# Kernel tuning notes

Measured on AMD Instinct MI355X. Metric: run time of the kernel, lower is better.

The kernel has to match this reference:

```python
"""Two-layer bidirectional hybrid encoder trunk with post-norm DeepNorm residuals.

Each layer runs one combined input projection. Its output columns are partitioned between two
parallel head groups that read the same residual-stream input:
  group A: multi-head latent attention (low-rank q / kv compression with RMS-normed latents,
           decoupled rotary key shared by all heads), dense bidirectional, swept in 128-query blocks;
  group B: windowed grouped-query attention (|i - j| <= 128) with a learned per-head sink logit,
           full-head-dim rotary, computed on banded 128-blocks.
Each group output is RMS-normalised, the groups are concatenated and passed through one output
projection, then x <- LN(alpha * x + mixer(x)).
The channel mixer is a dense SwiGLU on even layers and a top-2-of-8 expert SwiGLU on odd layers,
then x <- LN(alpha * x + ffn(x)).

Input  x: (BATCH, SEQ, D_MODEL) float32.   Output: (BATCH, SEQ, D_MODEL).
"""
import jax
import jax.numpy as jnp
from jax import lax

D_MODEL = 2048
BATCH = 1
SEQ = 16384
DEPTH = 2

MLA_HEADS = D_MODEL // 256
MLA_NOPE_DIM = 128
MLA_ROPE_DIM = 64
MLA_V_DIM = 128
Q_LORA = D_MODEL // 4
KV_LORA = D_MODEL // 8
SWA_HEADS = D_MODEL // 256
SWA_KV_HEADS = SWA_HEADS // 4
SWA_HEAD_DIM = 128
WINDOW = 128
Q_BLOCK = 128
ROPE_THETA = 10000.0
MLA_OUT = MLA_HEADS * MLA_V_DIM
SWA_OUT = SWA_HEADS * SWA_HEAD_DIM
D_MIX = MLA_OUT + SWA_OUT
C_Q_END = Q_LORA
C_KV_END = C_Q_END + KV_LORA
K_PE_END = C_KV_END + MLA_ROPE_DIM
Q_S_END = K_PE_END + SWA_HEADS * SWA_HEAD_DIM
K_S_END = Q_S_END + SWA_KV_HEADS * SWA_HEAD_DIM
IN_COLS = K_S_END + SWA_KV_HEADS * SWA_HEAD_DIM
D_FF_DENSE = 5632
N_EXPERTS = 8
TOP_K = 2
D_FF_EXPERT = 7168
MOE_BLOCK = 512
N_DENSE = (DEPTH + 1) // 2
N_MOE = DEPTH // 2
ALPHA = (2 * DEPTH) ** 0.25
BETA = (8 * DEPTH) ** -0.25
LN_EPS = 1e-5
RMS_EPS = 1e-6
NEG_INF = -1e30


def layer_norm(x, g, b):
    xf = x.astype(jnp.float32)
    mu = jnp.mean(xf, axis=-1, keepdims=True)
    var = jnp.mean(jnp.square(xf - mu), axis=-1, keepdims=True)
    y = (xf - mu) * lax.rsqrt(var + LN_EPS) * g.astype(jnp.float32) + b.astype(jnp.float32)
    return y.astype(x.dtype)


def rms_norm(x, g):
    xf = x.astype(jnp.float32)
    y = xf * lax.rsqrt(jnp.mean(jnp.square(xf), axis=-1, keepdims=True) + RMS_EPS) * g.astype(jnp.float32)
    return y.astype(x.dtype)


def rope_tables(seq, dim):
    inv_freq = ROPE_THETA ** (-jnp.arange(0, dim, 2, dtype=jnp.float32) / dim)
    ang = jnp.arange(seq, dtype=jnp.float32)[:, None] * inv_freq[None, :]
    return jnp.cos(ang), jnp.sin(ang)


def apply_rope(t, cos, sin):
    tf = t.astype(jnp.float32)
    t1, t2 = jnp.split(tf, 2, axis=-1)
    c = cos[None, :, None, :]
    s = sin[None, :, None, :]
    return jnp.concatenate([t1 * c - t2 * s, t2 * c + t1 * s], axis=-1).astype(t.dtype)


def mla_attention(q_nope, q_pe, k_nope, k_pe, v):
    B, S, H, _ = q_nope.shape
    nb = S // Q_BLOCK
    scale = (MLA_NOPE_DIM + MLA_ROPE_DIM) ** -0.5
    qn = q_nope.reshape(B, nb, Q_BLOCK, H, MLA_NOPE_DIM).transpose(1, 0, 2, 3, 4)
    qp = q_pe.reshape(B, nb, Q_BLOCK, H, MLA_ROPE_DIM).transpose(1, 0, 2, 3, 4)

    def one_block(args):
        qn_b, qp_b = args
        s = (jnp.einsum('bqhd,bkhd->bhqk', qn_b, k_nope, preferred_element_type=jnp.float32)
             + jnp.einsum('bqhr,bkr->bhqk', qp_b, k_pe, preferred_element_type=jnp.float32)) * scale
        p = jax.nn.softmax(s, axis=-1).astype(v.dtype)
        return jnp.einsum('bhqk,bkhv->bqhv', p, v)

    o = lax.map(one_block, (qn, qp))
    return o.transpose(1, 0, 2, 3, 4).reshape(B, S, H, MLA_V_DIM)


def windowed_sink_gqa(q, k, v, sink):
    B, S, Hq, D = q.shape
    Hkv = k.shape[2]
    G = Hq // Hkv
    nb = S // Q_BLOCK
    qb = q.reshape(B, nb, Q_BLOCK, Hkv, G, D)
    pad = ((0, 0), (Q_BLOCK, Q_BLOCK), (0, 0), (0, 0))
    kp = jnp.pad(k, pad).reshape(B, nb + 2, Q_BLOCK, Hkv, D)
    vp = jnp.pad(v, pad).reshape(B, nb + 2, Q_BLOCK, Hkv, D)
    kb = jnp.concatenate([kp[:, :-2], kp[:, 1:-1], kp[:, 2:]], axis=2)
    vb = jnp.concatenate([vp[:, :-2], vp[:, 1:-1], vp[:, 2:]], axis=2)
    blk = jnp.arange(nb)[:, None] * Q_BLOCK
    qpos = blk + jnp.arange(Q_BLOCK)[None, :]
    kpos = blk - Q_BLOCK + jnp.arange(3 * Q_BLOCK)[None, :]
    mask = ((jnp.abs(qpos[:, :, None] - kpos[:, None, :]) <= WINDOW)
            & (kpos[:, None, :] >= 0) & (kpos[:, None, :] < S))
    s = jnp.einsum('bnqhgd,bnkhd->bnhgqk', qb, kb, preferred_element_type=jnp.float32) * (D ** -0.5)
    s = jnp.where(mask[None, :, None, None, :, :], s, NEG_INF)
    sink_f = sink.astype(jnp.float32).reshape(Hkv, G)[None, None, :, :, None, None]
    m = jnp.maximum(jnp.max(s, axis=-1, keepdims=True), sink_f)
    e = jnp.exp(s - m)
    p = (e / (jnp.sum(e, axis=-1, keepdims=True) + jnp.exp(sink_f - m))).astype(v.dtype)
    o = jnp.einsum('bnhgqk,bnkhd->bnqhgd', p, vb)
    return o.reshape(B, S, Hq, D)


def token_mixer(x, w_in, g_cq, w_qb, g_ckv, w_kvb, sink, g_out_mla, g_out_swa, w_out,
                cos_m, sin_m, cos_s, sin_s):
    B, S, _ = x.shape
    proj = x @ w_in
    c_q, c_kv, k_pe, q_s, k_s, v_s = jnp.split(
        proj, [C_Q_END, C_KV_END, K_PE_END, Q_S_END, K_S_END], axis=-1)
    q = (rms_norm(c_q, g_cq) @ w_qb).reshape(B, S, MLA_HEADS, MLA_NOPE_DIM + MLA_ROPE_DIM)
    q_nope = q[..., :MLA_NOPE_DIM]
    q_pe = apply_rope(q[..., MLA_NOPE_DIM:], cos_m, sin_m)
    kv = (rms_norm(c_kv, g_ckv) @ w_kvb).reshape(B, S, MLA_HEADS, MLA_NOPE_DIM + MLA_V_DIM)
    k_nope = kv[..., :MLA_NOPE_DIM]
    v_m = kv[..., MLA_NOPE_DIM:]
    k_pe = apply_rope(k_pe[:, :, None, :], cos_m, sin_m)[:, :, 0, :]
    o_mla = mla_attention(q_nope, q_pe, k_nope, k_pe, v_m).reshape(B, S, MLA_OUT)
    q_s = apply_rope(q_s.reshape(B, S, SWA_HEADS, SWA_HEAD_DIM), cos_s, sin_s)
    k_s = apply_rope(k_s.reshape(B, S, SWA_KV_HEADS, SWA_HEAD_DIM), cos_s, sin_s)
    v_s = v_s.reshape(B, S, SWA_KV_HEADS, SWA_HEAD_DIM)
    o_swa = windowed_sink_gqa(q_s, k_s, v_s, sink).reshape(B, S, SWA_OUT)
    merged = jnp.concatenate([rms_norm(o_mla, g_out_mla), rms_norm(o_swa, g_out_swa)], axis=-1)
    return merged @ w_out


def swiglu(x, wg, wu, wd):
    return (jax.nn.silu(x @ wg) * (x @ wu)) @ wd


def moe_swiglu(x, w_router, wg, wu, wd):
    B, S, D = x.shape
    N = B * S
    NK = N * TOP_K
    xf = x.reshape(N, D)
    logits = (xf @ w_router).astype(jnp.float32)
    top_l, top_e = lax.top_k(logits, TOP_K)
    gates = jax.nn.softmax(top_l, axis=-1).astype(x.dtype)
    flat_e = top_e.reshape(-1)
    flat_tok = jnp.repeat(jnp.arange(N, dtype=jnp.int32), TOP_K)
    flat_g = gates.reshape(-1)
    order = jnp.argsort(flat_e)
    se, stok, sg = flat_e[order], flat_tok[order], flat_g[order]
    counts = jnp.bincount(flat_e, length=N_EXPERTS)
    offs = jnp.cumsum(counts) - counts
    padded = (counts + MOE_BLOCK - 1) // MOE_BLOCK * MOE_BLOCK
    pad_end = jnp.cumsum(padded)
    pad_offs = pad_end - padded
    dest = pad_offs[se] + jnp.arange(NK, dtype=jnp.int32) - offs[se]
    cap = -(-NK // MOE_BLOCK) * MOE_BLOCK + N_EXPERTS * MOE_BLOCK
    n_blk = cap // MOE_BLOCK
    tok_buf = jnp.zeros((cap,), jnp.int32).at[dest].set(stok)
    gate_buf = jnp.zeros((cap,), x.dtype).at[dest].set(sg)
    blk_e = jnp.minimum(jnp.searchsorted(pad_end, jnp.arange(n_blk) * MOE_BLOCK, side='right'),
                        N_EXPERTS - 1).astype(jnp.int32)
    xs = xf[tok_buf].reshape(n_blk, MOE_BLOCK, D)

    def expert_block(args):
        xb, e = args
        return (jax.nn.silu(xb @ wg[e]) * (xb @ wu[e])) @ wd[e]

    ys = lax.map(expert_block, (xs, blk_e)).reshape(cap, D)
    out = jnp.zeros((N, D), x.dtype).at[tok_buf].add(ys * gate_buf[:, None])
    return out.reshape(B, S, D)


def setup_inputs(seed: int = 0) -> dict:
    key = jax.random.key(seed)
    ks = jax.random.split(key, 24)

    def nrm(k, shape, scale):
        return jax.random.normal(k, shape, jnp.float32) * scale

    def gain(k, shape):
        return 1.0 + 0.02 * jax.random.normal(k, shape, jnp.float32)

    x = jax.random.normal(ks[0], (BATCH, SEQ, D_MODEL), jnp.float32)
    v_cols = SWA_KV_HEADS * SWA_HEAD_DIM
    in_scale = jnp.concatenate([jnp.ones((IN_COLS - v_cols,), jnp.float32),
                                jnp.full((v_cols,), BETA, jnp.float32)])
    w_in = nrm(ks[1], (DEPTH, D_MODEL, IN_COLS), D_MODEL ** -0.5) * in_scale
    g_cq = gain(ks[2], (DEPTH, Q_LORA))
    w_qb = nrm(ks[3], (DEPTH, Q_LORA, MLA_HEADS * (MLA_NOPE_DIM + MLA_ROPE_DIM)), Q_LORA ** -0.5)
    g_ckv = gain(ks[4], (DEPTH, KV_LORA))
    kv_scale = jnp.tile(jnp.concatenate([jnp.ones((MLA_NOPE_DIM,), jnp.float32),
                                         jnp.full((MLA_V_DIM,), BETA, jnp.float32)]), MLA_HEADS)
    w_kvb = nrm(ks[5], (DEPTH, KV_LORA, MLA_HEADS * (MLA_NOPE_DIM + MLA_V_DIM)), KV_LORA ** -0.5) * kv_scale
    sink = nrm(ks[6], (DEPTH, SWA_HEADS), 0.5)
    g_out_mla = gain(ks[7], (DEPTH, MLA_OUT))
    g_out_swa = gain(ks[8], (DEPTH, SWA_OUT))
    w_out = nrm(ks[9], (DEPTH, D_MIX, D_MODEL), D_MIX ** -0.5 * BETA)
    ln1_g = gain(ks[10], (DEPTH, D_MODEL))
    ln1_b = nrm(ks[11], (DEPTH, D_MODEL), 0.02)
    dense_wg = nrm(ks[12], (N_DENSE, D_MODEL, D_FF_DENSE), D_MODEL ** -0.5 * BETA)
    dense_wu = nrm(ks[13], (N_DENSE, D_MODEL, D_FF_DENSE), D_MODEL ** -0.5 * BETA)
    dense_wd = nrm(ks[14], (N_DENSE, D_FF_DENSE, D_MODEL), D_FF_DENSE ** -0.5 * BETA)
    router_w = nrm(ks[15], (N_MOE, D_MODEL, N_EXPERTS), D_MODEL ** -0.5)
    moe_wg = nrm(ks[16], (N_MOE, N_EXPERTS, D_MODEL, D_FF_EXPERT), D_MODEL ** -0.5 * BETA)
    moe_wu = nrm(ks[17], (N_MOE, N_EXPERTS, D_MODEL, D_FF_EXPERT), D_MODEL ** -0.5 * BETA)
    moe_wd = nrm(ks[18], (N_MOE, N_EXPERTS, D_FF_EXPERT, D_MODEL), D_FF_EXPERT ** -0.5 * BETA)
    ln2_g = gain(ks[19], (DEPTH, D_MODEL))
    ln2_b = nrm(ks[20], (DEPTH, D_MODEL), 0.02)
    return {'x': x, 'w_in': w_in, 'g_cq': g_cq, 'w_qb': w_qb, 'g_ckv': g_ckv, 'w_kvb': w_kvb,
            'sink': sink, 'g_out_mla': g_out_mla, 'g_out_swa': g_out_swa, 'w_out': w_out,
            'ln1_g': ln1_g, 'ln1_b': ln1_b, 'dense_wg': dense_wg, 'dense_wu': dense_wu,
            'dense_wd': dense_wd, 'router_w': router_w, 'moe_wg': moe_wg, 'moe_wu': moe_wu,
            'moe_wd': moe_wd, 'ln2_g': ln2_g, 'ln2_b': ln2_b}


def reference(x, w_in, g_cq, w_qb, g_ckv, w_kvb, sink, g_out_mla, g_out_swa, w_out,
              ln1_g, ln1_b, dense_wg, dense_wu, dense_wd, router_w, moe_wg, moe_wu, moe_wd,
              ln2_g, ln2_b):
    S = x.shape[1]
    cos_m, sin_m = rope_tables(S, MLA_ROPE_DIM)
    cos_s, sin_s = rope_tables(S, SWA_HEAD_DIM)
    for l in range(DEPTH):
        mix = token_mixer(x, w_in[l], g_cq[l], w_qb[l], g_ckv[l], w_kvb[l], sink[l],
                          g_out_mla[l], g_out_swa[l], w_out[l], cos_m, sin_m, cos_s, sin_s)
        x = layer_norm(ALPHA * x + mix, ln1_g[l], ln1_b[l])
        j = l // 2
        if l % 2 == 0:
            ffn = swiglu(x, dense_wg[j], dense_wu[j], dense_wd[j])
        else:
            ffn = moe_swiglu(x, router_w[j], moe_wg[j], moe_wu[j], moe_wd[j])
        x = layer_norm(ALPHA * x + ffn, ln2_g[l], ln2_b[l])
    return x
```

## Files before the change

### kernel.hip

```cpp
#include <hip/hip_runtime.h>
#include <cstdio>
#include <cstdint>

#define LAS __attribute__((address_space(3)))
#define GAS __attribute__((address_space(1)))
typedef unsigned short bf16_t;
typedef short bf16x8 __attribute__((ext_vector_type(8)));
typedef short s16x4 __attribute__((ext_vector_type(4)));
typedef float f32x4 __attribute__((ext_vector_type(4)));
typedef float f32x16 __attribute__((ext_vector_type(16)));
typedef unsigned u32x4 __attribute__((ext_vector_type(4)));
typedef unsigned u32x2 __attribute__((ext_vector_type(2)));

constexpr int S = 16384, D = 2048, DEPTH = 2;
constexpr int IN_COLS = 2368, IN_PAD = 2560, QCOLS = 1536, KVCOLS = 2048, QLORA = 512, KVLORA = 256;
constexpr int FF = 5632, FFE = 7168, NE = 8;
constexpr int MOE_ROWS = 34816;
constexpr float ALPHA = 1.41421356237309515f, LN_EPS = 1e-5f, RMS_EPS = 1e-6f;
constexpr float SCALE_MLA = 0.07216878364870322f, SCALE_SWA = 0.08838834764831845f;

__device__ __forceinline__ unsigned cvt_pk_bf16(float lo, float hi) { unsigned r; asm volatile("v_cvt_pk_bf16_f32 %0, %1, %2" : "=v"(r) : "v"(lo), "v"(hi)); return r; }

__device__ __forceinline__ unsigned pk_fp8x4(float a, float b, float c, float d) { int w = 0; w = __builtin_amdgcn_cvt_pk_fp8_f32(a, b, w, false); w = __builtin_amdgcn_cvt_pk_fp8_f32(c, d, w, true); return (unsigned)w; }
typedef int v6i32 __attribute__((ext_vector_type(6)));
typedef unsigned u32x6 __attribute__((ext_vector_type(6)));
__device__ __forceinline__ u32x6 mx6_block(const f32x16 lo, const f32x16 hi, unsigned& sb) {
    float am = 0.f;
#pragma unroll
    for (int i = 0; i < 16; ++i) am = fmaxf(am, fmaxf(fabsf(lo[i]), fabsf(hi[i])));
    const unsigned bits = __float_as_uint(am);
    int e = (int)((bits >> 23) & 255u) - 126 - (((bits & 0x7fffffu) <= 0x700000u) ? 3 : 2);
    e = e < -120 ? -120 : e;
    const float scale = __uint_as_float((unsigned)(e + 127) << 23);
    sb = (unsigned)(e + 127) * 0x01010101u;
    u32x6 q;
    asm("v_cvt_scalef32_2xpk16_fp6_f32 %0, %1, %2, %3" : "=&v"(q) : "v"(lo), "v"(hi), "v"(scale));
    return q;
}
constexpr float X8_SCALE = 4.f, W8UP_SCALE = 64.f, W8DN_SCALE = 128.f, H8_SCALE = 16.f;
__device__ __forceinline__ int tid_opaque() { int t = threadIdx.x; asm volatile("" : "+v"(t)); return t; }

constexpr size_t MiB = 1u << 20;
constexpr size_t WS_CTL = 0, CTL_ZERO_BYTES = 1 * MiB;
constexpr size_t WS_COSM = 1 * MiB, WS_SINM = 3 * MiB, WS_COSS = 5 * MiB, WS_SINS = 9 * MiB;
constexpr size_t WS_PARTQ = 13 * MiB, WS_PARTKV = 14 * MiB, WS_PARTO = 15 * MiB;
constexpr size_t WS_SEL = 16 * MiB, WS_GATE = WS_SEL + 128 * 1024, WS_DEST = WS_GATE + 128 * 1024, WS_WGCNT = WS_DEST + 128 * 1024, WS_MOEMETA = WS_WGCNT + 32 * 1024, WS_ST1 = WS_MOEMETA + 4096, WS_ST2 = WS_ST1 + 128 * 1024;
constexpr size_t WS_W = 17 * MiB;
constexpr size_t SZ_WIN = (size_t)IN_PAD * D * 2, SZ_WQ = (size_t)QCOLS * QLORA * 2, SZ_WKV = (size_t)KVCOLS * KVLORA * 2, SZ_WOUT = (size_t)D * D * 2;
constexpr size_t WS_WIN = WS_W, WS_WQ = WS_WIN + 2 * SZ_WIN, WS_WKV = WS_WQ + 2 * SZ_WQ, WS_WOUT = WS_WKV + 2 * SZ_WKV;
constexpr size_t WS_WGU = WS_WOUT + 2 * SZ_WOUT, WS_WD = WS_WGU + (size_t)2 * FF * D, WS_WMGU = WS_WD + (size_t)D * FF;
constexpr size_t WS_WMD = WS_WMGU + (size_t)NE * 2 * FFE * D, WS_XA = WS_WMD + (size_t)NE * D * FFE;
constexpr size_t WS_XB = WS_XA + (size_t)S * D * 4, WS_X8 = WS_XB + (size_t)S * D * 2, WS_SCR = WS_X8 + (size_t)S * D;
constexpr size_t WS_CQ = WS_SCR, WS_CKV = WS_CQ + (size_t)S * 512 * 2, WS_KPE = WS_CKV + (size_t)S * 256 * 2, WS_QS = WS_KPE + (size_t)S * 64 * 2;
constexpr size_t WS_KS = WS_QS + (size_t)S * 1024 * 2, WS_VS = WS_KS + (size_t)S * 256 * 2, WS_Q = WS_VS + (size_t)S * 256 * 2, WS_KV = WS_Q + (size_t)S * QCOLS * 2;
constexpr size_t WS_OBUF = WS_KV + (size_t)S * KVCOLS * 2, WS_ATT_END = WS_OBUF + (size_t)S * D * 2;
constexpr size_t WS_XS = WS_SCR, WS_H = WS_XS + (size_t)MOE_ROWS * D * 2, WS_END0 = WS_H + (size_t)MOE_ROWS * FFE, WS_END = WS_END0 > WS_ATT_END ? WS_END0 : WS_ATT_END;
constexpr size_t WS_YP = (WS_END + 255) / 256 * 256, WS_END2 = WS_YP + (size_t)7 * 128 * 65536 * 2;
constexpr size_t WS_VT = (WS_END2 + 255) / 256 * 256, WS_END3 = WS_VT + (size_t)8 * 128 * S;
constexpr size_t WS_TAILMAP = WS_CTL + 512 * 1024;
static_assert(WS_H + (size_t)S * FF <= WS_END, "scratch union");
static_assert(WS_WIN % 256 == 0 && WS_XA % 256 == 0 && WS_H % 256 == 0 && WS_Q % 256 == 0, "alignment");
constexpr int CW_TMO = 0, CW_BAR = 4096;

#define XB_TMO      128
#define XB_XCNT(j)  (256  + 64 * (j))
#define XB_XSUB(j)  (1280 + 64 * (j))
#define XB_XGEN(j)  (2304 + 64 * (j))
#define XB_TOP      3328
#define XB_TOPGEN   3392
#define XCD_BAR_WORDS 3456
#define XB_SPIN_CAP (1u << 18)
__device__ __forceinline__ unsigned xb_ld(unsigned* p)              { return __hip_atomic_load(p, __ATOMIC_RELAXED, __HIP_MEMORY_SCOPE_AGENT); }
__device__ __forceinline__ unsigned xb_add(unsigned* p, unsigned v) { return __hip_atomic_fetch_add(p, v, __ATOMIC_RELAXED, __HIP_MEMORY_SCOPE_AGENT); }
__device__ __forceinline__ unsigned xb_xcc_id() { return (unsigned)__builtin_amdgcn_s_getreg((3 << 11) | 20) & 0xFu; }
#define XB_SPIN(cond, bar) do { unsigned _sp = 0; while (cond) { __builtin_amdgcn_s_sleep(1); \
    if ((++_sp & 255u) == 0u) { if (xb_ld(&(bar)[XB_TMO])) break; if (_sp > XB_SPIN_CAP) { atomicAdd(&(bar)[XB_TMO], 1u); break; } } } } while (0)
struct XcdBarrier { unsigned* bar; unsigned x; volatile LAS unsigned* st; };
__device__ __forceinline__ XcdBarrier xcd_barrier_post(unsigned* bar, volatile LAS unsigned* st) {
    XcdBarrier b; b.bar = bar; b.x = xb_xcc_id(); b.st = st;
    if (threadIdx.x == 0) (void)xb_add(&bar[XB_XCNT(b.x)], 1u);
    return b;
}
__device__ __forceinline__ void xcd_barrier_complete(unsigned* bar, unsigned x, unsigned& nloc, unsigned& nx) {
    const unsigned G = gridDim.x * gridDim.y * gridDim.z;
    unsigned sum, cnt, mine, sp = 0u;
    for (;;) {
        sum = 0u; cnt = 0u; mine = 0u;
#pragma unroll
        for (unsigned j = 0; j < 16; ++j) { const unsigned c = xb_ld(&bar[XB_XCNT(j)]); sum += c; cnt += (c > 0u) ? 1u : 0u; mine = (j == x) ? c : mine; }
        if (sum == G) break;
        __builtin_amdgcn_s_sleep(1);
        if ((++sp & 255u) == 0u) { if (xb_ld(&bar[XB_TMO])) break; if (sp > XB_SPIN_CAP) { atomicAdd(&bar[XB_TMO], 1u); break; } }
    }
    nloc = mine > 0u ? mine : 1u; nx = cnt > 0u ? cnt : 1u;
}
__device__ __forceinline__ void xcd_barrier(const XcdBarrier& b) {
    asm volatile("s_waitcnt vmcnt(0)" ::: "memory");
    __syncthreads();
    if (threadIdx.x == 0) {
        unsigned* bar = b.bar;
        __builtin_amdgcn_s_waitcnt(0);
        unsigned nloc = b.st[0], nx = b.st[1];
        if (nloc == 0u) { xcd_barrier_complete(bar, b.x, nloc, nx); b.st[0] = nloc; b.st[1] = nx; }
        const unsigned old = xb_add(&bar[XB_XSUB(b.x)], 1u);
        const unsigned gen = old / nloc;
        if (old + 1u == (gen + 1u) * nloc) {
            __builtin_amdgcn_fence(__ATOMIC_RELEASE, "agent");
            asm volatile("s_waitcnt vmcnt(0)" ::: "memory");
            const unsigned og = xb_add(&bar[XB_TOP], 1u);
            const unsigned tg = og / nx;
            if (og + 1u == (tg + 1u) * nx) xb_add(&bar[XB_TOPGEN], 1u);
            else XB_SPIN(xb_ld(&bar[XB_TOPGEN]) == tg, bar);
            __builtin_amdgcn_fence(__ATOMIC_ACQUIRE, "agent");
            xb_add(&bar[XB_XGEN(b.x)], 1u);
            asm volatile("s_waitcnt vmcnt(0)" ::: "memory");
        } else {
            XB_SPIN(xb_ld(&bar[XB_XGEN(b.x)]) == gen, bar);
            __builtin_amdgcn_fence(__ATOMIC_ACQUIRE, "agent");
            asm volatile("s_waitcnt vmcnt(0)" ::: "memory");
        }
    }
    __syncthreads();
}

namespace pg8 {
constexpr int BM = 256, BK = 64, HALF = 128, HTB = HALF * BK * 2, STAGE_BYTES = 8 * HTB, NXCD = 8, WGM = 8;
__host__ __device__ __forceinline__ int lds_byte(int r, int c) { const int st = (r >> 4) * 2 + (c >> 5), rr = r & 15, cc = c & 31, ob = rr * 64 + cc * 2; return st * 1024 + (ob ^ (((ob >> 9) & 1) << 5)); }
__host__ __device__ __forceinline__ void stage_rc(int b, int& R, int& C) { const int st = b / 1024, sb = b % 1024, swz = sb ^ (((sb >> 9) & 1) << 5); R = (st >> 1) * 16 + swz / 64; C = (st & 1) * 32 + (swz % 64) / 2; }
__host__ __device__ __forceinline__ int perm32(int rho) { const int n = rho >> 4, i = rho & 15; return 8 * (i >> 2) + 4 * n + (i & 3); }
struct Unit { int pm, pn, aux, kx; };
struct Gemm { const bf16_t* A; const bf16_t* Bt; int K; };
struct StaticOrder {
    static constexpr bool KSPLIT = false;
    int nM, nN, nwg, G, c;
    __device__ void init(int M, int N, int G_, int c_) { nM = M / BM; nN = N / BM; nwg = nM * nN; G = G_; c = c_; }
    __device__ bool next(int i, Unit& u) const {
        const long L = (long)i * G + c; if (L >= nwg) return false;
        int wgid = (int)L; { const int q = nwg / NXCD, r = nwg % NXCD, xcd = wgid % NXCD, off = wgid / NXCD; wgid = (xcd < r ? xcd * (q + 1) : r * (q + 1) + (xcd - r) * q) + off; }
        const int nig = WGM * nN, gid = wgid / nig, fm = gid * WGM, gsz = (nM - fm) < WGM ? (nM - fm) : WGM;
        u.pm = fm + ((wgid % nig) % gsz); u.pn = (wgid % nig) / gsz; u.aux = u.pn; return true;
    }
};
struct MoeOrder {
    static constexpr bool KSPLIT = false;
    int pb[9], NT, G, c, nwg;
    __device__ __forceinline__ bool next(int i, Unit& u) const { return at((long)i * G + c, u); }
    __device__ __forceinline__ bool at(long L, Unit& u) const {
        if (L >= nwg) return false;
        int wgid = (int)L; { const int q = nwg / NXCD, r = nwg % NXCD, xcd = wgid % NXCD, off = wgid / NXCD; wgid = (xcd < r ? xcd * (q + 1) : r * (q + 1) + (xcd - r) * q) + off; }
        int e = 0;
#pragma unroll
        for (int k = 1; k < 8; ++k) e += (wgid >= pb[k] * NT) ? 1 : 0;
        int pbe = pb[0], pbn = pb[1];
#pragma unroll
        for (int k = 1; k < 8; ++k) { if (e == k) { pbe = pb[k]; pbn = pb[k + 1]; } }
        const int l = wgid - pbe * NT, Pe = pbn - pbe;
        const int nig = WGM * NT, gid = l / nig, fm = gid * WGM, gsz = (Pe - fm) < WGM ? (Pe - fm) : WGM;
        u.pm = pbe + fm + ((l % nig) % gsz); const int pn = (l % nig) / gsz; u.pn = e * NT + pn; u.aux = pn; return true;
    }
};

struct TableOrder {
    static constexpr bool KSPLIT = false;
    const LAS int* tab; int n;
    __device__ __forceinline__ bool next(int i, Unit& u) const {
        if (i >= n) return false;
        u.pm = __builtin_amdgcn_readfirstlane(tab[4 * i]); u.pn = __builtin_amdgcn_readfirstlane(tab[4 * i + 1]); u.aux = __builtin_amdgcn_readfirstlane(tab[4 * i + 2]); return true;
    }
};
struct TableOrderK {
    static constexpr bool KSPLIT = true;
    const LAS int* tab; int n;
    __device__ __forceinline__ bool next(int i, Unit& u) const {
        if (i >= n) return false;
        u.pm = __builtin_amdgcn_readfirstlane(tab[4 * i]); u.pn = __builtin_amdgcn_readfirstlane(tab[4 * i + 1]); u.aux = __builtin_amdgcn_readfirstlane(tab[4 * i + 2]); u.kx = __builtin_amdgcn_readfirstlane(tab[4 * i + 3]); return true;
    }
};
typedef int v8i32 __attribute__((ext_vector_type(8)));
template <class Epi, class Sched, bool ALIGN_EPI, bool SP2, int FMT = 0>
__device__ __forceinline__ void gemm_phase(LAS unsigned char* lds, const Gemm g, const Sched& S, const Epi& E) {
    const int tid = tid_opaque(), wid = __builtin_amdgcn_readfirstlane(tid >> 6), lane = tid & 63, wr = wid >> 2, wc = wid & 3, fr = lane & 15, fq = lane >> 4;
    constexpr bool F8 = (FMT != 0);
    const int K = g.K, RB = F8 ? K : 2 * K, nt = RB / 128;
    unsigned voffA, voffB;
    { int R, C; stage_rc(tid * 16, R, C); const int Rb = Epi::PERM ? ((R & ~31) + perm32(R & 31)) : R; voffA = (unsigned)(R * RB + C * 2); voffB = (unsigned)(Rb * RB + C * 2); }
    const size_t rstep = (size_t)64 * RB;
    const size_t kstep = (size_t)(BK * 2);
    const size_t hstep = (size_t)HALF * RB;
    const size_t tstep = 2 * hstep;
    const unsigned ldsw = (unsigned)wid * 1024u;
    const int aoff = lds_byte(wr * 64 + fr, fq * 8), boff = lds_byte(wc * 32 + fr, fq * 8);
#define PG8_SA(b, h) (((b) * 2 + (h)) * HTB)
#define PG8_SB(b, h) ((4 + (b) * 2 + (h)) * HTB)
#define PG8_STAGE(bufoff, gbase, voff) do { _Pragma("unroll") for (int _i = 0; _i < 2; ++_i) \
        __builtin_amdgcn_global_load_lds((const unsigned*)((const char*)(gbase) + _i * rstep + (voff)), (LAS unsigned*)(lds + (bufoff) + ldsw + _i * 8192), 16, 0, 0); } while (0)
#define PG8_LDA(dst, b, h) do { _Pragma("unroll") for (int m = 0; m < 4; ++m) _Pragma("unroll") for (int k = 0; k < 2; ++k) dst[m][k] = *(const LAS bf16x8*)(lds + PG8_SA(b, h) + aoff + m * 2048 + k * 1024); } while (0)
#define PG8_LDB(dst, b, h) do { _Pragma("unroll") for (int n = 0; n < 2; ++n) _Pragma("unroll") for (int k = 0; k < 2; ++k) dst[n][k] = *(const LAS bf16x8*)(lds + PG8_SB(b, h) + boff + n * 2048 + k * 1024); } while (0)
#define PG8_CAT(x) __builtin_shufflevector(__builtin_bit_cast(u32x4, x[0]), __builtin_bit_cast(u32x4, x[1]), 0, 1, 2, 3, 4, 5, 6, 7)
#define PG8_D6(x) __builtin_bit_cast(v6i32, __builtin_shufflevector(__builtin_bit_cast(u32x4, x[0]), __builtin_bit_cast(u32x4, x[1]), 0, 1, 2, 3, 4, 5))
#define PG8_S6(x) ((int)__builtin_bit_cast(u32x4, x[1])[2])
#define PG8_MMA(ai, bj, At, Bt) do { __builtin_amdgcn_s_setprio(1); if constexpr (FMT == 1) { _Pragma("unroll") for (int m = 0; m < 4; ++m) _Pragma("unroll") for (int n = 0; n < 2; ++n) \
        asm volatile("v_mfma_f32_16x16x128_f8f6f4 %0, %1, %2, %0" : "+v"(acc[ai][bj][m][n]) : "v"(__builtin_bit_cast(v8i32, PG8_CAT(Bt[n]))), "v"(__builtin_bit_cast(v8i32, PG8_CAT(At[m])))); } \
        else if constexpr (FMT == 2) { _Pragma("unroll") for (int m = 0; m < 4; ++m) _Pragma("unroll") for (int n = 0; n < 2; ++n) \
        acc[ai][bj][m][n] = __builtin_amdgcn_mfma_scale_f32_16x16x128_f8f6f4(__builtin_bit_cast(v8i32, PG8_CAT(Bt[n])), __builtin_bit_cast(v8i32, PG8_CAT(At[m])), acc[ai][bj][m][n], 2, 2, 0, PG8_S6(Bt[n]), 0, PG8_S6(At[m])); } \
        else { _Pragma("unroll") for (int m = 0; m < 4; ++m) _Pragma("unroll") for (int n = 0; n < 2; ++n) _Pragma("unroll") for (int k = 0; k < 2; ++k) \
        acc[ai][bj][m][n] = __builtin_amdgcn_mfma_f32_16x16x32_bf16(Bt[n][k], At[m][k], acc[ai][bj][m][n], 0, 0, 0); } __builtin_amdgcn_s_setprio(0); } while (0)
#define PG8_WAIT_V(n) asm volatile("s_waitcnt vmcnt(" #n ")" ::: "memory")
#define PG8_WAIT_L(n) asm volatile("s_waitcnt lgkmcnt(" #n ")" ::: "memory")
#define PG8_BAR __builtin_amdgcn_s_barrier()
#define PG8_SCHED __builtin_amdgcn_sched_barrier(0)
    Unit cur, nxt; int ui = 0;
    if (!S.next(0, cur)) return;
    constexpr bool KS = Sched::KSPLIT;
    auto k_off = [&](const Unit& u) -> size_t { if constexpr (KS) { if (u.kx) return (size_t)((u.kx >> 8) & 255) * (size_t)(nt / (u.kx >> 16)) * 128; } return 0; };
    auto k_cnt = [&](const Unit& u) -> int { if constexpr (KS) { if (u.kx) return nt / (u.kx >> 16); } return nt; };
    int ntc = k_cnt(cur);
    f32x4 acc[2][2][4][2];
#pragma unroll
    for (int a = 0; a < 2; ++a)
#pragma unroll
        for (int b = 0; b < 2; ++b)
#pragma unroll
            for (int m = 0; m < 4; ++m)
#pragma unroll
                for (int n = 0; n < 2; ++n) acc[a][b][m][n] = (f32x4){0.f, 0.f, 0.f, 0.f};
    bf16x8 At[4][2], B0[2][2], B1[2][2];
    const char* cA = (const char*)g.A + (size_t)cur.pm * tstep + k_off(cur); const char* cB = (const char*)g.Bt + (size_t)cur.pn * tstep + k_off(cur);
    if constexpr (SP2) {
        PG8_STAGE(PG8_SB(0, 0), cB, voffB); PG8_STAGE(PG8_SB(0, 1), cB + hstep, voffB); PG8_STAGE(PG8_SA(0, 0), cA, voffA); PG8_STAGE(PG8_SA(0, 1), cA + hstep, voffA);
        if (wr == 1) PG8_BAR;
        PG8_WAIT_V(2); PG8_BAR;
        PG8_STAGE(PG8_SB(1, 0), cB + kstep, voffB); PG8_STAGE(PG8_SA(1, 0), cA + kstep, voffA); PG8_STAGE(PG8_SB(1, 1), cB + hstep + kstep, voffB);
        PG8_WAIT_V(6); PG8_BAR;
    } else {
        PG8_STAGE(PG8_SB(0, 0), cB, voffB); PG8_STAGE(PG8_SA(0, 0), cA, voffA); PG8_STAGE(PG8_SB(0, 1), cB + hstep, voffB); PG8_STAGE(PG8_SA(0, 1), cA + hstep, voffA);
        if (wr == 1) PG8_BAR;
        PG8_WAIT_V(4); PG8_BAR;
        PG8_STAGE(PG8_SB(1, 0), cB + kstep, voffB); PG8_STAGE(PG8_SA(1, 0), cA + kstep, voffA); PG8_STAGE(PG8_SB(1, 1), cB + hstep + kstep, voffB);
        PG8_WAIT_V(6); PG8_BAR;
    }
    for (;;) {
        const bool has_next = S.next(ui + 1, nxt);
        const char* nA = has_next ? (const char*)g.A + (size_t)nxt.pm * tstep + k_off(nxt) : cA; const char* nB = has_next ? (const char*)g.Bt + (size_t)nxt.pn * tstep + k_off(nxt) : cB;
        for (int t = 0; t < ntc; t += 2) {
            if constexpr (Epi::MID_T >= 0) { if (t == Epi::MID_T) { const int l2 = tid_opaque() & 63; E.mid(acc, cur, wr, wc, l2 & 15, l2 >> 4); } }
            const bool last = (t == ntc - 2);
            const char* a1 = cA + (size_t)(t + 1) * kstep;
            const char* a2 = last ? nA : cA + (size_t)(t + 2) * kstep; const char* b2 = last ? nB : cB + (size_t)(t + 2) * kstep;
            const char* a3 = a2 + kstep; const char* b3 = b2 + kstep;
            if constexpr (SP2) {
            PG8_LDB(B0, 0, 0); PG8_LDB(B1, 0, 1); PG8_SCHED; PG8_LDA(At, 0, 0); PG8_STAGE(PG8_SA(1, 1), a1 + hstep, voffA);
            PG8_WAIT_V(8); PG8_WAIT_L(0); PG8_BAR; PG8_MMA(0, 0, At, B0); PG8_MMA(0, 1, At, B1); PG8_BAR; PG8_SCHED;
            PG8_LDA(At, 0, 1); PG8_STAGE(PG8_SB(0, 0), b2, voffB); PG8_STAGE(PG8_SB(0, 1), b2 + hstep, voffB); PG8_STAGE(PG8_SA(0, 0), a2, voffA);
            PG8_WAIT_V(8); PG8_WAIT_L(0); PG8_BAR; PG8_MMA(1, 0, At, B0); PG8_MMA(1, 1, At, B1); PG8_BAR; PG8_SCHED;
            PG8_LDB(B0, 1, 0); PG8_LDB(B1, 1, 1); PG8_SCHED; PG8_LDA(At, 1, 0); PG8_STAGE(PG8_SA(0, 1), a2 + hstep, voffA);
            PG8_WAIT_V(8); PG8_WAIT_L(0); PG8_BAR; PG8_MMA(0, 0, At, B0); PG8_MMA(0, 1, At, B1); PG8_BAR; PG8_SCHED;
            PG8_LDA(At, 1, 1); PG8_STAGE(PG8_SB(1, 0), b3, voffB); PG8_STAGE(PG8_SB(1, 1), b3 + hstep, voffB); PG8_STAGE(PG8_SA(1, 0), a3, voffA);
            PG8_WAIT_V(8); PG8_WAIT_L(0); PG8_BAR; PG8_MMA(1, 0, At, B0); PG8_MMA(1, 1, At, B1); PG8_BAR; PG8_SCHED;
            } else {
            PG8_LDB(B0, 0, 0); PG8_SCHED; PG8_LDA(At, 0, 0); PG8_STAGE(PG8_SA(1, 1), a1 + hstep, voffA);
            PG8_WAIT_L(8); PG8_BAR; PG8_WAIT_L(0); PG8_MMA(0, 0, At, B0); PG8_BAR; PG8_SCHED;
            PG8_LDB(B1, 0, 1); PG8_STAGE(PG8_SB(0, 0), b2, voffB);
            PG8_BAR; PG8_WAIT_L(0); PG8_MMA(0, 1, At, B1); PG8_BAR;
            PG8_LDA(At, 0, 1); PG8_STAGE(PG8_SA(0, 0), a2, voffA);
            PG8_BAR; PG8_WAIT_L(0); PG8_MMA(1, 0, At, B0); PG8_BAR; PG8_SCHED;
            PG8_STAGE(PG8_SB(0, 1), b2 + hstep, voffB);
            PG8_WAIT_V(6); PG8_BAR; PG8_MMA(1, 1, At, B1); PG8_BAR;
            PG8_LDB(B0, 1, 0); PG8_SCHED; PG8_LDA(At, 1, 0); PG8_STAGE(PG8_SA(0, 1), a2 + hstep, voffA);
            PG8_WAIT_L(8); PG8_BAR; PG8_WAIT_L(0); PG8_MMA(0, 0, At, B0); PG8_BAR; PG8_SCHED;
            PG8_LDB(B1, 1, 1); PG8_STAGE(PG8_SB(1, 0), b3, voffB);
            PG8_BAR; PG8_WAIT_L(0); PG8_MMA(0, 1, At, B1); PG8_BAR;
            PG8_LDA(At, 1, 1); PG8_STAGE(PG8_SA(1, 0), a3, voffA);
            PG8_BAR; PG8_WAIT_L(0); PG8_MMA(1, 0, At, B0); PG8_BAR; PG8_SCHED;
            PG8_STAGE(PG8_SB(1, 1), b3 + hstep, voffB);
            PG8_WAIT_V(6); PG8_BAR; PG8_MMA(1, 1, At, B1); PG8_BAR;
            }
        }
        if constexpr (ALIGN_EPI) { if (wr == 0) PG8_BAR; }
        if constexpr (F8) asm volatile("s_nop 15\n\ts_nop 15" ::: "memory");
        { const int l2 = tid_opaque() & 63; E(acc, cur, wr, wc, l2 & 15, l2 >> 4); }
        if (!has_next) break;
#pragma unroll
        for (int a = 0; a < 2; ++a)
#pragma unroll
            for (int b = 0; b < 2; ++b)
#pragma unroll
                for (int m = 0; m < 4; ++m)
#pragma unroll
                    for (int n = 0; n < 2; ++n) acc[a][b][m][n] = (f32x4){0.f, 0.f, 0.f, 0.f};
        cur = nxt; cA = nA; cB = nB; ++ui; ntc = k_cnt(cur);
        if constexpr (ALIGN_EPI) { if (wr == 1) PG8_BAR; }
    }
    PG8_WAIT_V(0);
    if constexpr (!ALIGN_EPI) { if (wr == 0) PG8_BAR; }
    PG8_BAR;
#undef PG8_SA
#undef PG8_SB
#undef PG8_STAGE
#undef PG8_LDA
#undef PG8_LDB
#undef PG8_MMA
#undef PG8_CAT
#undef PG8_D6
#undef PG8_S6
#undef PG8_WAIT_V
#undef PG8_WAIT_L
#undef PG8_BAR
#undef PG8_SCHED
}

__device__ __forceinline__ u32x4 pack8(const f32x4 a, const f32x4 b) { u32x4 w; w.x = cvt_pk_bf16(a[0], a[1]); w.y = cvt_pk_bf16(a[2], a[3]); w.z = cvt_pk_bf16(b[0], b[1]); w.w = cvt_pk_bf16(b[2], b[3]); return w; }
__device__ __forceinline__ u32x2 pack4(const f32x4 a) { u32x2 w; w.x = cvt_pk_bf16(a[0], a[1]); w.y = cvt_pk_bf16(a[2], a[3]); return w; }

constexpr int RM_BITS = 4;
template <int B = RM_BITS>
__device__ __forceinline__ f32x4 rmant(const f32x4 v) {
    f32x4 r;
#pragma unroll
    for (int i = 0; i < 4; ++i) r[i] = __uint_as_float((__float_as_uint(v[i]) + (1u << (22 - B))) & ~((1u << (23 - B)) - 1u));
    return r;
}

struct EpiInProj {
    static constexpr int MID_T = -1;
    static constexpr bool PERM = true;
    bf16_t *cq, *ckv, *kpe, *qs, *ks, *vs; float *partq, *partkv; const float *cosm, *sinm, *coss, *sins;
    __device__ __forceinline__ void operator()(const f32x4 (&acc)[2][2][4][2], const Unit& u, int wr, int wc, int fr, int fq) const {
        const int row0 = u.pm * BM + wr * 64 + fr;
#pragma unroll
        for (int bj = 0; bj < 2; ++bj) {
            const int tc0 = u.aux * BM + bj * HALF + wc * 32 + fq * 8;
            if (tc0 < 768) {
                bf16_t* base; float* part; int ld, col, ps;
                if (tc0 < 512) { base = cq; ld = 512; col = tc0; part = partq; ps = 16; } else { base = ckv; ld = 256; col = tc0 - 512; part = partkv; ps = 8; }
#pragma unroll
                for (int ai = 0; ai < 2; ++ai)
#pragma unroll
                    for (int m = 0; m < 4; ++m) { const int row = row0 + ai * HALF + m * 16; const f32x4 v0 = acc[ai][bj][m][0], v1 = acc[ai][bj][m][1];
                        *(u32x4*)(base + (size_t)row * ld + col) = pack8(v0, v1);
                        float ss = (v0[0] * v0[0] + v0[1] * v0[1]) + (v0[2] * v0[2] + v0[3] * v0[3]) + (v1[0] * v1[0] + v1[1] * v1[1]) + (v1[2] * v1[2] + v1[3] * v1[3]);
                        ss += __shfl_xor(ss, 16); ss += __shfl_xor(ss, 32);
                        if (fq == 0) part[(size_t)row * ps + (col >> 5)] = ss; }
            } else if (tc0 < 2112) {
                bf16_t* base; const float *ct, *st; int ld, col, half, tw, g;
                if (tc0 < 832) { g = (tc0 - 768) >> 3; base = kpe; ld = 64; col = 4 * g; half = 32; ct = cosm; st = sinm; tw = 32; }
                else if (tc0 < 1856) { const int j = tc0 - 832; g = (j & 127) >> 3; base = qs; ld = 1024; col = (j >> 7) * 128 + 4 * g; half = 64; ct = coss; st = sins; tw = 64; }
                else { const int j = tc0 - 1856; g = (j & 127) >> 3; base = ks; ld = 256; col = (j >> 7) * 128 + 4 * g; half = 64; ct = coss; st = sins; tw = 64; }
#pragma unroll
                for (int ai = 0; ai < 2; ++ai)
#pragma unroll
                    for (int m = 0; m < 4; ++m) { const int row = row0 + ai * HALF + m * 16; const f32x4 x1 = acc[ai][bj][m][0], x2 = acc[ai][bj][m][1];
                        const f32x4 c = *(const f32x4*)(ct + (size_t)row * tw + 4 * g), s = *(const f32x4*)(st + (size_t)row * tw + 4 * g);
                        const f32x4 o1 = x1 * c - x2 * s, o2 = x2 * c + x1 * s;
                        if (tc0 < 832) { unsigned char* kp = (unsigned char*)kpe + (size_t)row * 64 + col;
                            *(unsigned*)kp = pk_fp8x4(o1[0], o1[1], o1[2], o1[3]); *(unsigned*)(kp + 32) = pk_fp8x4(o2[0], o2[1], o2[2], o2[3]); }
                        else { *(u32x2*)(base + (size_t)row * ld + col) = pack4(o1); *(u32x2*)(base + (size_t)row * ld + col + half) = pack4(o2); } }
            } else if (tc0 < 2368) {
                const int col = tc0 - 2112;
#pragma unroll
                for (int ai = 0; ai < 2; ++ai)
#pragma unroll
                    for (int m = 0; m < 4; ++m) { const int row = row0 + ai * HALF + m * 16; *(u32x4*)(vs + (size_t)row * 256 + col) = pack8(acc[ai][bj][m][0], acc[ai][bj][m][1]); }
            }
        }
    }
};
struct EpiQ {
    static constexpr int MID_T = -1;
    static constexpr bool PERM = true;
    bf16_t* q; const float *partq, *cosm, *sinm;
    __device__ __forceinline__ void operator()(const f32x4 (&acc)[2][2][4][2], const Unit& u, int wr, int wc, int fr, int fq) const {
        const int row0 = u.pm * BM + wr * 64 + fr;
        float rs[2][4];
#pragma unroll
        for (int ai = 0; ai < 2; ++ai)
#pragma unroll
            for (int m = 0; m < 4; ++m) { const f32x4* p = (const f32x4*)(partq + (size_t)(row0 + ai * HALF + m * 16) * 16); const f32x4 s = (p[0] + p[1]) + (p[2] + p[3]);
                rs[ai][m] = 1.0f / sqrtf(((s[0] + s[1]) + (s[2] + s[3])) * (1.0f / 512.0f) + RMS_EPS); }
#pragma unroll
        for (int bj = 0; bj < 2; ++bj) {
            const int tc0 = u.aux * BM + bj * HALF + wc * 32 + fq * 8, head = tc0 / 192, j = tc0 - head * 192;
            if (j < 128) {
#pragma unroll
                for (int ai = 0; ai < 2; ++ai)
#pragma unroll
                    for (int m = 0; m < 4; ++m) { const int row = row0 + ai * HALF + m * 16; *(u32x4*)(q + (size_t)row * QCOLS + tc0) = pack8(rmant(acc[ai][bj][m][0] * rs[ai][m]), rmant(acc[ai][bj][m][1] * rs[ai][m])); }
            } else {
                const int g = (j - 128) >> 3, col = head * 192 + 128 + 4 * g;
#pragma unroll
                for (int ai = 0; ai < 2; ++ai)
#pragma unroll
                    for (int m = 0; m < 4; ++m) { const int row = row0 + ai * HALF + m * 16; const f32x4 x1 = acc[ai][bj][m][0] * rs[ai][m], x2 = acc[ai][bj][m][1] * rs[ai][m];
                        const f32x4 c = *(const f32x4*)(cosm + (size_t)row * 32 + 4 * g), s = *(const f32x4*)(sinm + (size_t)row * 32 + 4 * g);
                        const f32x4 r1 = x1 * c - x2 * s, r2 = x2 * c + x1 * s; unsigned char* q8 = (unsigned char*)(q + (size_t)row * QCOLS + head * 192 + 128) + 4 * g;
                        *(unsigned*)q8 = pk_fp8x4(r1[0], r1[1], r1[2], r1[3]); *(unsigned*)(q8 + 32) = pk_fp8x4(r2[0], r2[1], r2[2], r2[3]); }
            }
        }
    }
};
struct EpiKV {
    static constexpr int MID_T = -1;
    static constexpr bool PERM = true;
    bf16_t* kv; const float* partkv; unsigned char* vt;
    __device__ __forceinline__ void operator()(const f32x4 (&acc)[2][2][4][2], const Unit& u, int wr, int wc, int fr, int fq) const {
        const int row0 = u.pm * BM + wr * 64 + fr;
#pragma unroll
        for (int ai = 0; ai < 2; ++ai)
#pragma unroll
            for (int m = 0; m < 4; ++m) { const int row = row0 + ai * HALF + m * 16; const f32x4* p = (const f32x4*)(partkv + (size_t)row * 8); const f32x4 s = p[0] + p[1];
                const float rs = 1.0f / sqrtf(((s[0] + s[1]) + (s[2] + s[3])) * (1.0f / 256.0f) + RMS_EPS);
                { const int col = u.aux * BM + wc * 32 + fq * 8; *(u32x4*)(kv + (size_t)row * KVCOLS + col) = pack8(rmant(acc[ai][0][m][0] * rs), rmant(acc[ai][0][m][1] * rs)); }
                { const f32x4 v0 = acc[ai][1][m][0] * rs, v1 = acc[ai][1][m][1] * rs; const unsigned w0 = pk_fp8x4(v0[0], v0[1], v0[2], v0[3]), w1 = pk_fp8x4(v1[0], v1[1], v1[2], v1[3]);
                  unsigned char* o = vt + ((size_t)(u.aux * 128 + wc * 32 + fq * 8)) * S + row;
#pragma unroll
                  for (int i = 0; i < 4; ++i) { o[(size_t)i * S] = (unsigned char)(w0 >> (8 * i)); o[(size_t)(4 + i) * S] = (unsigned char)(w1 >> (8 * i)); } } }
    }
};
struct EpiResid {
    static constexpr int MID_T = -1;
    static constexpr bool PERM = true;
    const float* xin; float* y; float sc;
    __device__ __forceinline__ void operator()(const f32x4 (&acc)[2][2][4][2], const Unit& u, int wr, int wc, int fr, int fq) const {
        const int row0 = u.pm * BM + wr * 64 + fr;
#pragma unroll
        for (int ai = 0; ai < 2; ++ai)
#pragma unroll
            for (int m = 0; m < 4; ++m) { const size_t ro = (size_t)(row0 + ai * HALF + m * 16) * D;
#pragma unroll
                for (int bj = 0; bj < 2; ++bj) { const size_t o = ro + u.aux * BM + bj * HALF + wc * 32 + fq * 8;
                    const f32x4 a0 = *(const f32x4*)(xin + o), a1 = *(const f32x4*)(xin + o + 4);
                    *(f32x4*)(y + o) = a0 * ALPHA + acc[ai][bj][m][0] * sc; *(f32x4*)(y + o + 4) = a1 * ALPHA + acc[ai][bj][m][1] * sc; }
                asm volatile("" ::: "memory"); }
    }
};
struct EpiResidLN {
    static constexpr int MID_T = -1;
    static constexpr bool PERM = true, PROBE2 = false;
    const float* yin; float* y; float sc; const float* st; const float* g; const float* b;
    __device__ __forceinline__ void operator()(const f32x4 (&acc)[2][2][4][2], const Unit& u, int wr, int wc, int fr, int fq) const {
        const int row0 = u.pm * BM + wr * 64 + fr, col0 = u.aux * BM + wc * 32 + fq * 8;
        f32x4 gg[2][2], bb[2][2];
#pragma unroll
        for (int bj = 0; bj < 2; ++bj)
#pragma unroll
            for (int n = 0; n < 2; ++n) { gg[bj][n] = *(const f32x4*)(g + col0 + bj * HALF + 4 * n); bb[bj][n] = *(const f32x4*)(b + col0 + bj * HALF + 4 * n); }
#pragma unroll
        for (int ai = 0; ai < 2; ++ai)
#pragma unroll
            for (int m = 0; m < 4; ++m) { const int row = row0 + ai * HALF + m * 16; const size_t ro = (size_t)row * D; const float mu = st[2 * row], rs = st[2 * row + 1];
#pragma unroll
                for (int bj = 0; bj < 2; ++bj) { const size_t o = ro + col0 + bj * HALF;
                    const f32x4 a0 = *(const f32x4*)(yin + o), a1 = *(const f32x4*)(yin + o + 4);
                    const f32x4 x0 = (a0 - mu) * rs * gg[bj][0] + bb[bj][0], x1 = (a1 - mu) * rs * gg[bj][1] + bb[bj][1];
                    *(f32x4*)(y + o) = x0 * ALPHA + acc[ai][bj][m][0] * sc; *(f32x4*)(y + o + 4) = x1 * ALPHA + acc[ai][bj][m][1] * sc; }
                asm volatile("" ::: "memory"); }
    }
};
template <bool LNIN> struct EpiOutProj {
    static constexpr bool PERM = true, PROBE2 = false; static constexpr int MID_T = 16;
    const float* xin; float* y; const float* parto; const float* st; const float* g; const float* b;
    __device__ __forceinline__ void sums(int row, float& a, float& c) const { const f32x4* p = (const f32x4*)(parto + (size_t)row * 16); const f32x4 u = p[0] + p[1], v = p[2] + p[3];
        a = ((u[0] + u[1]) + (u[2] + u[3])) * (1.0f / 1024.0f) + RMS_EPS; c = ((v[0] + v[1]) + (v[2] + v[3])) * (1.0f / 1024.0f) + RMS_EPS; }
    __device__ __forceinline__ void mid(f32x4 (&acc)[2][2][4][2], const Unit& u, int wr, int wc, int fr, int fq) const {
        const int row0 = u.pm * BM + wr * 64 + fr;
#pragma unroll
        for (int ai = 0; ai < 2; ++ai)
#pragma unroll
            for (int m = 0; m < 4; ++m) { float a, c; sums(row0 + ai * HALF + m * 16, a, c); const float r = sqrtf(c / a);
#pragma unroll
                for (int bj = 0; bj < 2; ++bj) { acc[ai][bj][m][0] *= r; acc[ai][bj][m][1] *= r; } }
    }
    __device__ __forceinline__ void operator()(const f32x4 (&acc)[2][2][4][2], const Unit& u, int wr, int wc, int fr, int fq) const {
        const int row0 = u.pm * BM + wr * 64 + fr, col0 = u.aux * BM + wc * 32 + fq * 8;
        f32x4 gg[2][2], bb[2][2];
        if (LNIN) {
#pragma unroll
            for (int bj = 0; bj < 2; ++bj)
#pragma unroll
                for (int n = 0; n < 2; ++n) { gg[bj][n] = *(const f32x4*)(g + col0 + bj * HALF + 4 * n); bb[bj][n] = *(const f32x4*)(b + col0 + bj * HALF + 4 * n); }
        }
#pragma unroll
        for (int ai = 0; ai < 2; ++ai)
#pragma unroll
            for (int m = 0; m < 4; ++m) { const int row = row0 + ai * HALF + m * 16; const size_t ro = (size_t)row * D; float a, c; sums(row, a, c); const float rsw = 1.0f / sqrtf(c);
                float mu = 0.f, rs = 1.f; if (LNIN) { mu = st[2 * row]; rs = st[2 * row + 1]; }
#pragma unroll
                for (int bj = 0; bj < 2; ++bj) { const size_t o = ro + col0 + bj * HALF;
                    f32x4 x0 = *(const f32x4*)(xin + o), x1 = *(const f32x4*)(xin + o + 4);
                    if (LNIN) { x0 = (x0 - mu) * rs * gg[bj][0] + bb[bj][0]; x1 = (x1 - mu) * rs * gg[bj][1] + bb[bj][1]; }
                    *(f32x4*)(y + o) = x0 * ALPHA + acc[ai][bj][m][0] * rsw; *(f32x4*)(y + o + 4) = x1 * ALPHA + acc[ai][bj][m][1] * rsw; }
                asm volatile("" ::: "memory"); }
    }
};
struct EpiSwiglu8 {
    static constexpr int MID_T = -1;
    static constexpr bool PERM = true;
    unsigned char* h; int ldh; float sc;
    __device__ __forceinline__ void operator()(const f32x4 (&acc)[2][2][4][2], const Unit& u, int wr, int wc, int fr, int fq) const {
        const int row0 = u.pm * BM + wr * 64 + fr, col = u.aux * HALF + wc * 32 + fq * 8;
#pragma unroll
        for (int ai = 0; ai < 2; ++ai)
#pragma unroll
            for (int m = 0; m < 4; ++m) { f32x4 r0, r1;
#pragma unroll
                for (int k = 0; k < 4; ++k) { const float g0 = acc[ai][0][m][0][k] * sc, g1 = acc[ai][0][m][1][k] * sc;
                    r0[k] = __builtin_amdgcn_fmed3f(g0 * __builtin_amdgcn_rcpf(1.0f + __builtin_amdgcn_exp2f(-1.4426950408889634f * g0)) * (acc[ai][1][m][0][k] * (sc * H8_SCALE)), -448.f, 448.f);
                    r1[k] = __builtin_amdgcn_fmed3f(g1 * __builtin_amdgcn_rcpf(1.0f + __builtin_amdgcn_exp2f(-1.4426950408889634f * g1)) * (acc[ai][1][m][1][k] * (sc * H8_SCALE)), -448.f, 448.f); }
                u32x2 w; w.x = pk_fp8x4(r0[0], r0[1], r0[2], r0[3]); w.y = pk_fp8x4(r1[0], r1[1], r1[2], r1[3]);
                *(u32x2*)(h + (size_t)(row0 + ai * HALF + m * 16) * ldh + col) = w; }
    }
};
struct EpiSwiglu6 {
    static constexpr bool PERM = true, PROBE2 = false; static constexpr int MID_T = -1;
    unsigned char* h; int ldh;
    __device__ __forceinline__ void operator()(const f32x4 (&acc)[2][2][4][2], const Unit& u, int wr, int wc, int fr, int fq) const {
#pragma unroll
        for (int ai = 0; ai < 2; ++ai) {
            float v[4][8];
#pragma unroll
            for (int m = 0; m < 4; ++m)
#pragma unroll
                for (int c = 0; c < 8; ++c) { const float g = acc[ai][0][m][c >> 2][c & 3], uu = acc[ai][1][m][c >> 2][c & 3];
                    v[m][c] = g * __builtin_amdgcn_rcpf(1.0f + __builtin_amdgcn_exp2f(-1.4426950408889634f * g)) * uu; }
            float s1[2][2][8];
#pragma unroll
            for (int mm = 0; mm < 2; ++mm)
#pragma unroll
                for (int c = 0; c < 8; ++c) { auto r = __builtin_amdgcn_permlane32_swap(__float_as_uint(v[mm][c]), __float_as_uint(v[mm + 2][c]), false, false);
                    s1[mm][0][c] = __uint_as_float(r[0]); s1[mm][1][c] = __uint_as_float(r[1]); }
            f32x16 lo, hi;
#pragma unroll
            for (int hh = 0; hh < 2; ++hh)
#pragma unroll
                for (int c = 0; c < 8; ++c) { auto r = __builtin_amdgcn_permlane16_swap(__float_as_uint(s1[0][hh][c]), __float_as_uint(s1[1][hh][c]), false, false);
                    if (hh == 0) { lo[c] = __uint_as_float(r[0]); lo[8 + c] = __uint_as_float(r[1]); } else { hi[c] = __uint_as_float(r[0]); hi[8 + c] = __uint_as_float(r[1]); } }
            unsigned sb; const u32x6 q = mx6_block(lo, hi, sb);
            unsigned char* o = h + (size_t)(u.pm * BM + ai * HALF + wr * 64 + fq * 16 + fr) * ldh + u.aux * 128 + 16 * wc;
            *(u32x4*)o = (u32x4){q[0], q[1], q[2], q[3]}; *(u32x4*)(o + 64) = (u32x4){q[4], q[5], sb, 0u};
        }
    }
};
struct EpiBf16Out {
    static constexpr int MID_T = -1;
    static constexpr bool PERM = true;
    bf16_t* o; int ld; float sc;
    __device__ __forceinline__ void operator()(const f32x4 (&acc)[2][2][4][2], const Unit& u, int wr, int wc, int fr, int fq) const {
        const int row0 = u.pm * BM + wr * 64 + fr;
#pragma unroll
        for (int ai = 0; ai < 2; ++ai)
#pragma unroll
            for (int m = 0; m < 4; ++m)
#pragma unroll
                for (int bj = 0; bj < 2; ++bj) *(u32x4*)(o + (size_t)(row0 + ai * HALF + m * 16) * ld + u.aux * BM + bj * HALF + wc * 32 + fq * 8) = pack8(acc[ai][bj][m][0] * sc, acc[ai][bj][m][1] * sc);
    }
};
struct EpiBf16OutK {
    static constexpr int MID_T = -1;
    static constexpr bool PERM = true;
    bf16_t* o; bf16_t* yp;
    __device__ __forceinline__ void operator()(const f32x4 (&acc)[2][2][4][2], const Unit& u, int wr, int wc, int fr, int fq) const {
        bf16_t* base; int ld;
        if (u.kx) { base = yp + ((size_t)(((u.kx >> 8) & 255) * 128 + (u.kx & 255) - 1) * 256 + wr * 64 + fr) * 256; ld = 256; }
        else { base = o + (size_t)(u.pm * BM + wr * 64 + fr) * D + u.aux * BM; ld = D; }
#pragma unroll
        for (int ai = 0; ai < 2; ++ai)
#pragma unroll
            for (int m = 0; m < 4; ++m)
#pragma unroll
                for (int bj = 0; bj < 2; ++bj) *(u32x4*)(base + (size_t)(ai * HALF + m * 16) * ld + bj * HALF + wc * 32 + fq * 8) = pack8(acc[ai][bj][m][0], acc[ai][bj][m][1]);
    }
};
}

namespace att {
constexpr int NW = 8, QBLK = 32, KVBLK = 64;
constexpr float THR = 8.f;
constexpr int PPITCH = 80;
constexpr int VPITCH = 80;
constexpr float THR8 = 3.f;
constexpr float PK8 = 4.f;
constexpr int SHM_V = KVBLK * 128 * 2, SHM_K = KVBLK * 272, SHM_P = KVBLK * PPITCH;
constexpr int OFF_V = 0, OFF_K = 3 * SHM_V, OFF_P = OFF_K + 2 * SHM_K,     OFF_WS = OFF_P + 2 * SHM_P, OFF_QP = OFF_WS + NW * 64 * 4, SHM_ATTN = OFF_QP + NW * 4096;
typedef LAS const char* lptr;
typedef short v4i16_t __attribute__((ext_vector_type(4)));
#define SBAR() __builtin_amdgcn_sched_barrier(0)
#define PIN(x) asm volatile("" : "+v"(x))
__device__ __forceinline__ int crow(int r, int hi) { return (r & 3) + 8 * (r >> 2) + 4 * hi; }
__device__ __forceinline__ bf16x8 ldk(lptr p) { return *(const LAS bf16x8*)p; }
__device__ __forceinline__ s16x4 vtr(lptr p) { return __builtin_bit_cast(s16x4, __builtin_amdgcn_ds_read_tr16_b64_v4i16((LAS v4i16_t*)p)); }
__device__ __forceinline__ int v_st(int k, int c) { const int kk = (k & ~0xC) | ((k & 4) << 1) | ((k & 8) >> 1); return ((kk >> 3) * 4 + (c >> 5)) * 512 + ((kk & 7) * 32 + (c & 31)) * 2; }
__device__ __forceinline__ int v_rd_base(int lane) { return ((lane & 3) << 3) | (((lane >> 2) & 3) << 6) | (((lane >> 4) & 1) << 5) | (((lane >> 5) & 1) << 8); }
__device__ __forceinline__ bf16x8 pk4(float a0, float a1, float a2, float a3, float a4, float a5, float a6, float a7) {
  const unsigned x0 = cvt_pk_bf16(a0, a1), x1 = cvt_pk_bf16(a2, a3), y0 = cvt_pk_bf16(a4, a5), y1 = cvt_pk_bf16(a6, a7);
  auto r0 = __builtin_amdgcn_permlane32_swap(x0, y0, false, false); auto r1 = __builtin_amdgcn_permlane32_swap(x1, y1, false, false);
  u32x4 w = {r0[0], r1[0], r0[1], r1[1]}; return __builtin_bit_cast(bf16x8, w);
}
constexpr int PD = 3;
__device__ __forceinline__ bf16x8 kfrag(lptr kb, int n) { const int d0 = n >> 1, h = n & 1; return ldk(kb + h * (32 * 272) + d0 * 32); }
typedef int v8i32_t __attribute__((ext_vector_type(8)));
__device__ __forceinline__ v8i32_t cat8(const bf16x8 a, const bf16x8 b) { return __builtin_bit_cast(v8i32_t, __builtin_shufflevector(__builtin_bit_cast(u32x4, a), __builtin_bit_cast(u32x4, b), 0, 1, 2, 3, 4, 5, 6, 7)); }
template <int NQ, bool DO_QK, bool DO_FIN>
__device__ __forceinline__ void phaseA(f32x16& C0, f32x16& C1, const f32x16& P0, const f32x16& P1, float alphaP, float& l_reg, bf16x8 (&pa)[4],
                                       lptr kb, lptr pb, const bf16x8 (&rq)[2], const bf16x8 (&qr)[8]) {
  constexpr bool R8 = NQ > 8;
  constexpr int NN = 16, NF = NN + (R8 ? 2 : 0);
  float s0 = 0.f, s1 = 0.f, s2 = 0.f, s3 = 0.f;
  bf16x8 f[NN + PD]; bf16x8 ra[2][2]; u32x4 pw[2] = {};
  if (DO_QK) {
#pragma unroll
    for (int n = 0; n < PD; ++n) f[n] = kfrag(kb, n);
  }
#pragma unroll
  for (int n = 0; n < NF; ++n) {
    if (DO_QK) {
      if (n < NN) {
        if (n + PD < NN) f[n + PD] = kfrag(kb, n + PD);
        if (R8) { if (n == 11) { ra[0][0] = ldk(pb); ra[0][1] = ldk(pb + 16); } if (n == 13) { ra[1][0] = ldk(pb + 32 * PPITCH); ra[1][1] = ldk(pb + 32 * PPITCH + 16); } }
        const bf16x8 qf = qr[n >> 1];
        if (n == 0)            C0 = __builtin_amdgcn_mfma_f32_32x32x16_bf16(f[n], qf, f32x16{}, 0, 0, 0);
        else if (n == 1)       C1 = __builtin_amdgcn_mfma_f32_32x32x16_bf16(f[n], qf, f32x16{}, 0, 0, 0);
        else if ((n & 1) == 0) C0 = __builtin_amdgcn_mfma_f32_32x32x16_bf16(f[n], qf, C0, 0, 0, 0);
        else                   C1 = __builtin_amdgcn_mfma_f32_32x32x16_bf16(f[n], qf, C1, 0, 0, 0);
      } else if (R8) {
        const int h = n - NN;
        if (h == 0) C0 = __builtin_amdgcn_mfma_scale_f32_32x32x64_f8f6f4(cat8(ra[0][0], ra[0][1]), cat8(rq[0], rq[1]), C0, 0, 0, 0, 0x7F7F7F7F, 0, 0x7F7F7F7F);
        else        C1 = __builtin_amdgcn_mfma_scale_f32_32x32x64_f8f6f4(cat8(ra[1][0], ra[1][1]), cat8(rq[0], rq[1]), C1, 0, 0, 0, 0x7F7F7F7F, 0, 0x7F7F7F7F);
      }
    }
    if (DO_FIN) {
#pragma unroll
      for (int e = n * 32 / NF; e < (n + 1) * 32 / NF; ++e) { const float v = e < 16 ? P0[e & 15] : P1[e & 15]; if ((e & 3) == 0) s0 += v; else if ((e & 3) == 1) s1 += v; else if ((e & 3) == 2) s2 += v; else s3 += v; }
      PIN(s0); PIN(s1); PIN(s2); PIN(s3);
      if (R8) {
        if (n == NF / 8 || n == 3 * NF / 8 || n == 5 * NF / 8 || n == 7 * NF / 8) {
          const int m = (n == NF / 8) ? 0 : (n == 3 * NF / 8) ? 1 : (n == 5 * NF / 8) ? 2 : 3;
          const unsigned X = pk_fp8x4(P0[4 * m], P0[4 * m + 1], P0[4 * m + 2], P0[4 * m + 3]), Y = pk_fp8x4(P1[4 * m], P1[4 * m + 1], P1[4 * m + 2], P1[4 * m + 3]);
          auto r = __builtin_amdgcn_permlane32_swap(X, Y, false, false);
          pw[m >> 1][2 * (m & 1)] = r[0]; pw[m >> 1][2 * (m & 1) + 1] = r[1]; PIN(pw[m >> 1]);
          if (m == 1) pa[0] = __builtin_bit_cast(bf16x8, pw[0]);
          if (m == 3) pa[1] = __builtin_bit_cast(bf16x8, pw[1]);
        }
      } else {
      if (n == NF / 8)     { pa[0] = pk4(P0[0], P0[1], P0[2], P0[3], P0[4], P0[5], P0[6], P0[7]); PIN(pa[0]); }
      if (n == 3 * NF / 8) { pa[1] = pk4(P0[8], P0[9], P0[10], P0[11], P0[12], P0[13], P0[14], P0[15]); PIN(pa[1]); }
      if (n == 5 * NF / 8) { pa[2] = pk4(P1[0], P1[1], P1[2], P1[3], P1[4], P1[5], P1[6], P1[7]); PIN(pa[2]); }
      if (n == 7 * NF / 8) { pa[3] = pk4(P1[8], P1[9], P1[10], P1[11], P1[12], P1[13], P1[14], P1[15]); PIN(pa[3]); }
      }
    }
    SBAR();
  }
  if (DO_FIN) { float ps = (s0 + s1) + (s2 + s3); auto rr = __builtin_amdgcn_permlane32_swap(__float_as_uint(ps), __float_as_uint(ps), false, false);
    ps = __uint_as_float(rr[0]) + __uint_as_float(rr[1]); l_reg = l_reg * alphaP + ps; }
}
template <bool R8, bool MASK, bool DO_PV, bool DO_SM>
__device__ __forceinline__ void phaseB(f32x16 (&o)[4], const bf16x8 (&pa)[4], f32x16& C0, f32x16& C1, float& m_reg, float& alpha, lptr vb, float Cs, float thr_raw, int qi, int k0, int hi) {
  s16x4 vl[16 + PD], vh[16 + PD]; bf16x8 fa[4][2];
  if (DO_PV && !R8) {
#pragma unroll
    for (int n = 0; n < PD; ++n) { const int d0 = n & 3, ks = n >> 2; vl[n] = vtr(vb + d0 * 512 + ks * 4096); vh[n] = vtr(vb + d0 * 512 + ks * 4096 + 2048); }
  }
  if (DO_PV && R8) { fa[0][0] = ldk(vb); fa[0][1] = ldk(vb + 16); }
  float mx = -3.0e38f, mnC = 0.f;
#pragma unroll
  for (int n = 0; n < 16; ++n) {
    if (DO_PV && R8) {
      if ((n & 3) == 1 && n < 12) { const int db = (n >> 2) + 1; fa[db][0] = ldk(vb + db * 32 * VPITCH); fa[db][1] = ldk(vb + db * 32 * VPITCH + 16); }
      if ((n & 3) == 0) { const int db = n >> 2; o[db] = __builtin_amdgcn_mfma_scale_f32_32x32x64_f8f6f4(cat8(fa[db][0], fa[db][1]), cat8(pa[0], pa[1]), o[db], 0, 0, 0, 0x7F7F7F7F, 0, 0x7F7F7F7F); }
    }
    if (DO_PV && !R8) {
      const int d0 = n & 3, ks = n >> 2;
      if (n + PD < 16) { const int d1 = (n + PD) & 3, k1 = (n + PD) >> 2; vl[n + PD] = vtr(vb + d1 * 512 + k1 * 4096); vh[n + PD] = vtr(vb + d1 * 512 + k1 * 4096 + 2048); }
      const bf16x8 vf = (bf16x8){vl[n][0], vl[n][1], vl[n][2], vl[n][3], vh[n][0], vh[n][1], vh[n][2], vh[n][3]};
      o[d0] = __builtin_amdgcn_mfma_f32_32x32x16_bf16(pa[ks], vf, o[d0], 0, 0, 0);
    }
    if (DO_SM) {
      if (n < 4) {
#pragma unroll
        for (int e = n * 8; e < n * 8 + 8; ++e) {
          if (MASK) { const int d = qi - (k0 + (e < 16 ? 0 : 32) + crow(e & 15, hi)); if (d > 128 || d < -128) { if (e < 16) C0[e & 15] = -1e30f; else C1[e & 15] = -1e30f; } }
          mx = fmaxf(mx, e < 16 ? C0[e & 15] : C1[e & 15]); }
        PIN(mx);
      } else if (n == 4) {
        auto rr = __builtin_amdgcn_permlane32_swap(__float_as_uint(mx), __float_as_uint(mx), false, false);
        const float pmax = fmaxf(__uint_as_float(rr[0]), __uint_as_float(rr[1]));
        const bool keep = __all(pmax - m_reg <= thr_raw);
        const float mn = keep ? m_reg : fmaxf(m_reg, pmax);
        alpha = __builtin_amdgcn_exp2f((m_reg - mn) * Cs); m_reg = mn; mnC = -mn * Cs + (R8 ? PK8 : 0.f); PIN(alpha); PIN(mnC);
      } else {
#pragma unroll
        for (int e = (n - 5) * 32 / 11; e < (n - 4) * 32 / 11; ++e) {
          if (e < 16) C0[e] = __builtin_amdgcn_exp2f(fmaf(C0[e], Cs, mnC)); else C1[e - 16] = __builtin_amdgcn_exp2f(fmaf(C1[e - 16], Cs, mnC)); }
        if ((n - 5) * 32 / 11 < 16) PIN(C0); if ((n - 4) * 32 / 11 > 16) PIN(C1);
      }
    }
    SBAR();
  }
}

template <int DQK, bool MASK, int LDQ, int LDK, int LDP, int LDV, int LDO>
__device__ __forceinline__ void attn_body(const bf16_t* __restrict__ Qb, const bf16_t* __restrict__ Kb, const bf16_t* __restrict__ Pb, const bf16_t* __restrict__ Vb,
                                          bf16_t* __restrict__ Ob, float* __restrict__ ssq, int q0, int kstart, int NT, float scale, float sink_raw, LAS char* lds) {
  constexpr int NQ = DQK / 16;
  constexpr bool R8 = NQ > 8;
  const float Cs = scale * 1.4426950408889634f, thr_raw = (R8 ? THR8 : THR) / scale;
  const int tid = tid_opaque(), wid = tid >> 6, lane = tid & 63, r32 = lane & 31, hi = lane >> 5;
  LAS char* V_lds = lds + OFF_V; LAS char* K_lds = lds + OFF_K; LAS char* P_lds = lds + OFF_P;
  LAS float* ws = (LAS float*)(lds + OFF_WS) + wid * 64; LAS float* li_l = ws; LAS float* al_l = ws + 32;
  float m_reg = MASK ? sink_raw : -1e30f, l_reg = MASK ? 1.f : 0.f; f32x16 o[4] = {}; bf16x8 qr[8];
  const bf16_t* Qw = Qb + (long)(wid * QBLK + r32) * LDQ + hi * 8;
  LAS char* Qp = lds + OFF_QP + wid * 4096 + lane * 16;
#pragma unroll
  for (int d0 = 0; d0 < 8; ++d0) qr[d0] = *reinterpret_cast<const bf16x8*>(Qw + d0 * 16);
  bf16x8 rq[2] = {};
  if (NQ > 8) {
    const unsigned char* q8 = (const unsigned char*)(Qb + (long)(wid * QBLK + r32) * LDQ + 128) + hi * 32;
    rq[0] = *reinterpret_cast<const bf16x8*>(q8); rq[1] = *reinterpret_cast<const bf16x8*>(q8 + 16);
  }
  const int sr = tid >> 4, sc = (tid & 15) * 8, vst0 = v_st(sr, sc), vst1 = v_st(32 + sr, sc);
  const int pr = tid >> 3, pc = (tid & 7) * 8;
  const lptr kb0 = (lptr)K_lds + r32 * 272 + hi * 16, pb0 = (lptr)P_lds + r32 * PPITCH + hi * 32, vb0 = R8 ? (lptr)V_lds + r32 * VPITCH + hi * 32 : (lptr)V_lds + v_rd_base(lane);
  const int qi = q0 + wid * QBLK + r32;
  bf16x8 vs0, vs1, ks0, ks1; u32x2 ps0;
  const unsigned voff0 = sr * LDV + sc, voff1 = (32 + sr) * LDV + sc, koff0 = sr * LDK + sc, koff1 = (32 + sr) * LDK + sc, poff = pr * LDP + pc, voff8 = (unsigned)(tid >> 2) * LDV + (tid & 3) * 16;
#define SLOAD(k0) do { const bf16_t* Kt = Kb + (long)(k0) * LDK; \
    if (R8) { vs0 = *reinterpret_cast<const bf16x8*>((const unsigned char*)Vb + (long)(k0) + voff8); } \
    else { const bf16_t* Vt = Vb + (long)(k0) * LDV; vs0 = *reinterpret_cast<const bf16x8*>(Vt + voff0); vs1 = *reinterpret_cast<const bf16x8*>(Vt + voff1); } \
    ks0 = *reinterpret_cast<const bf16x8*>(Kt + koff0); ks1 = *reinterpret_cast<const bf16x8*>(Kt + koff1); \
    if (NQ > 8) { const unsigned char* Pt = (const unsigned char*)Pb + (long)(k0) * LDP; ps0 = *reinterpret_cast<const u32x2*>(Pt + poff); } } while (0)
#define SWRITE(kb_, vo_) do { if (R8) { *(LAS bf16x8*)(V_lds + (vo_) + (tid >> 2) * VPITCH + (tid & 3) * 16) = vs0; } else { *(LAS bf16x8*)(V_lds + (vo_) + vst0) = vs0; *(LAS bf16x8*)(V_lds + (vo_) + vst1) = vs1; } \
    *(LAS bf16x8*)(K_lds + (kb_) * SHM_K + sr * 272 + sc * 2) = ks0; *(LAS bf16x8*)(K_lds + (kb_) * SHM_K + (32 + sr) * 272 + sc * 2) = ks1; \
    if (NQ > 8) *(LAS u32x2*)(P_lds + (kb_) * SHM_P + pr * PPITCH + pc) = ps0; } while (0)
#define SWAIT() asm volatile("s_waitcnt vmcnt(0)" ::: "memory")
#define RESC(a) do { if (__any((a) < 1.f)) { if (R8) { _Pragma("unroll") for (int d = 0; d < 4; ++d) o[d] *= (a); } else { if (hi == 0) al_l[r32] = (a); asm volatile("s_waitcnt lgkmcnt(0)" ::: "memory"); \
    _Pragma("unroll") for (int d = 0; d < 4; ++d) _Pragma("unroll") for (int r = 0; r < 16; ++r) o[d][r] *= al_l[crow(r, hi)]; } } } while (0)
#define ROTV() do { const int t_ = vprev; vprev = vcur; vcur = vnext; vnext = t_; } while (0)
  f32x16 pA0, pA1, pB0, pB1; float alA = 1.f, alB = 1.f; bf16x8 pa[4];
  int vprev = 0, vcur = SHM_V, vnext = 2 * SHM_V;
  SLOAD(kstart); SWAIT(); SWRITE(0, 0); __syncthreads();
  SLOAD(kstart + KVBLK);
  phaseA<NQ, true, false>(pA0, pA1, pA0, pA1, 1.f, l_reg, pa, kb0, pb0, rq, qr);
  SWAIT(); SWRITE(1, SHM_V);
  phaseB<R8, MASK, false, true>(o, pa, pA0, pA1, m_reg, alA, vb0, Cs, thr_raw, qi, kstart, hi);
  __syncthreads();
  for (int j = 1; j + 1 < NT; j += 2) {
    SBAR(); SLOAD(kstart + (j + 1) * KVBLK); SBAR();
    phaseA<NQ, true, true>(pB0, pB1, pA0, pA1, alA, l_reg, pa, kb0 + SHM_K, pb0 + SHM_P, rq, qr);
    SWAIT(); SWRITE(0, vnext);
    phaseB<R8, MASK, true, true>(o, pa, pB0, pB1, m_reg, alB, vb0 + vprev, Cs, thr_raw, qi, kstart + j * KVBLK, hi);
    RESC(alB); ROTV(); __syncthreads();
    SBAR(); if (j + 2 < NT) SLOAD(kstart + (j + 2) * KVBLK); SBAR();
    phaseA<NQ, true, true>(pA0, pA1, pB0, pB1, alB, l_reg, pa, kb0, pb0, rq, qr);
    if (j + 2 < NT) { SWAIT(); SWRITE(1, vnext); }
    phaseB<R8, MASK, true, true>(o, pa, pA0, pA1, m_reg, alA, vb0 + vprev, Cs, thr_raw, qi, kstart + (j + 1) * KVBLK, hi);
    RESC(alA); ROTV(); __syncthreads();
  }
  SBAR(); phaseA<NQ, true, true>(pB0, pB1, pA0, pA1, alA, l_reg, pa, kb0 + SHM_K, pb0 + SHM_P, rq, qr);
  phaseB<R8, MASK, true, true>(o, pa, pB0, pB1, m_reg, alB, vb0 + vprev, Cs, thr_raw, qi, kstart + (NT - 1) * KVBLK, hi);
  RESC(alB); ROTV();
  phaseA<NQ, false, true>(pA0, pA1, pB0, pB1, alB, l_reg, pa, kb0, pb0, rq, qr);
  phaseB<R8, MASK, true, false>(o, pa, pA0, pA1, m_reg, alA, vb0 + vprev, Cs, thr_raw, qi, 0, hi);
  if (R8) {
    const float rl = __builtin_amdgcn_rcpf(l_reg); float sq = 0.f; bf16_t* Orow = Ob + (long)(wid * QBLK + r32) * LDO + 4 * hi;
#pragma unroll
    for (int db = 0; db < 4; ++db)
#pragma unroll
      for (int g = 0; g < 4; ++g) { const float v0 = o[db][4 * g] * rl, v1 = o[db][4 * g + 1] * rl, v2 = o[db][4 * g + 2] * rl, v3 = o[db][4 * g + 3] * rl; sq += (v0 * v0 + v1 * v1) + (v2 * v2 + v3 * v3);
        u32x2 w; w.x = cvt_pk_bf16(v0, v1); w.y = cvt_pk_bf16(v2, v3); *(u32x2*)(Orow + db * 32 + 8 * g) = w; }
    auto rr = __builtin_amdgcn_permlane32_swap(__float_as_uint(sq), __float_as_uint(sq), false, false); sq = __uint_as_float(rr[0]) + __uint_as_float(rr[1]);
    if (hi == 0) ssq[(long)(wid * QBLK + r32) * 16] = sq;
  } else {
  if (hi == 0) li_l[r32] = l_reg; asm volatile("s_waitcnt lgkmcnt(0)" ::: "memory");
  bf16_t* Ow = Ob + (long)(wid * QBLK) * LDO;
#pragma unroll
  for (int r = 0; r < 16; ++r) { const int orow = crow(r, hi); const float rl = __builtin_amdgcn_rcpf(li_l[orow]); float sq = 0.f;
#pragma unroll
    for (int d0 = 0; d0 < 4; ++d0) { const float v = o[d0][r] * rl; sq += v * v; Ow[(long)orow * LDO + d0 * 32 + r32] = (bf16_t)(cvt_pk_bf16(v, v) & 0xffffu); }
#pragma unroll
    for (int s = 1; s < 32; s <<= 1) sq += __shfl_xor(sq, s);
    if (r32 == 0) ssq[(long)(wid * QBLK + orow) * 16] = sq; }
  }
  __syncthreads();
#undef SLOAD
#undef SWRITE
#undef SWAIT
#undef RESC
#undef ROTV
}
#undef SBAR
#undef PIN
}

constexpr int NWAVES = 8;
#ifndef PROBE_ATT
#define PROBE_ATT 1
#endif
#ifndef PROBE_PRO
#define PROBE_PRO 1
#endif
#ifndef PROBE_MOEUP
#define PROBE_MOEUP 1
#endif
constexpr int RING_BYTES = 133120;
constexpr int MISC_OFF = 139264, LDS_BYTES = 147456;
static_assert(att::SHM_ATTN <= MISC_OFF && RING_BYTES <= MISC_OFF, "LDS map");
constexpr int NPHASE = 21;

__device__ const float INVF[64] = {
 1.000000000e+00f, 8.659643531e-01f, 7.498942018e-01f, 6.493816376e-01f, 5.623413324e-01f, 4.869675338e-01f, 4.216965139e-01f, 3.651741147e-01f, 3.162277639e-01f, 2.738419771e-01f, 2.371373773e-01f, 2.053525001e-01f, 1.778279394e-01f, 1.539926529e-01f, 1.333521456e-01f, 1.154781953e-01f,
 1.000000015e-01f, 8.659642935e-02f, 7.498942316e-02f, 6.493816525e-02f, 5.623413250e-02f, 4.869675264e-02f, 4.216964915e-02f, 3.651741147e-02f, 3.162277490e-02f, 2.738419548e-02f, 2.371373773e-02f, 2.053525113e-02f, 1.778279431e-02f, 1.539926510e-02f, 1.333521400e-02f, 1.154781971e-02f,
 9.999999776e-03f, 8.659643121e-03f, 7.498942316e-03f, 6.493816152e-03f, 5.623413250e-03f, 4.869675264e-03f, 4.216964822e-03f, 3.651741194e-03f, 3.162277630e-03f, 2.738419687e-03f, 2.371373819e-03f, 2.053525066e-03f, 1.778279431e-03f, 1.539926510e-03f, 1.333521446e-03f, 1.154782018e-03f,
 1.000000047e-03f, 8.659643354e-04f, 7.498941850e-04f, 6.493816036e-04f, 5.623413017e-04f, 4.869675322e-04f, 4.216965172e-04f, 3.651741135e-04f, 3.162277571e-04f, 2.738419571e-04f, 2.371373703e-04f, 2.053525095e-04f, 1.778279402e-04f, 1.539926598e-04f, 1.333521504e-04f, 1.154782003e-04f };

struct Args { const float* in[21]; float* out; unsigned char* ws; int ph_lo, ph_hi; };

__device__ __forceinline__ float wave_sum(float v) {
#pragma unroll
    for (int o = 1; o < 64; o <<= 1) v += __shfl_xor(v, o);
    return v;
}
__device__ __forceinline__ void sincos_acc(float ang, float& sn, float& cs) {
    const double a = (double)ang;
    const double n = __builtin_rint(a * 0.63661977236758134308);
    double r = __builtin_fma(-n, 1.57079632679489655800, a); r = __builtin_fma(-n, 6.12323399573676603587e-17, r);
    const double r2 = r * r;
    double sp = 1.0 / 6227020800.0; sp = __builtin_fma(sp, r2, -1.0 / 39916800.0); sp = __builtin_fma(sp, r2, 1.0 / 362880.0); sp = __builtin_fma(sp, r2, -1.0 / 5040.0);
    sp = __builtin_fma(sp, r2, 1.0 / 120.0); sp = __builtin_fma(sp, r2, -1.0 / 6.0); sp = __builtin_fma(sp * r2, r, r);
    double cp = 1.0 / 479001600.0; cp = __builtin_fma(cp, r2, -1.0 / 3628800.0); cp = __builtin_fma(cp, r2, 1.0 / 40320.0); cp = __builtin_fma(cp, r2, -1.0 / 720.0);
    cp = __builtin_fma(cp, r2, 1.0 / 24.0); cp = __builtin_fma(cp, r2, -0.5); cp = __builtin_fma(cp, r2, 1.0);
    const int q = ((int)n) & 3;
    const double s_ = (q & 1) ? cp : sp, c_ = (q & 1) ? sp : cp;
    sn = (float)((q & 2) ? -s_ : s_); cs = (float)(((q + 1) & 2) ? -c_ : c_);
}

__device__ __forceinline__ int src_quad(int kind, int n, int coff) {
    if (kind == 0) return coff + n;
    if (kind == 1) {
        if (n < 768 || (n >= 2112 && n < 2368)) return n;
        if (n >= 2368) return -1;
        int base, half, j;
        if (n < 832) { base = 768; half = 32; j = n - 768; } else if (n < 1856) { j = (n - 832) & 127; base = n - j; half = 64; } else { j = (n - 1856) & 127; base = n - j; half = 64; }
        const int g = j >> 3, e = j & 7; return base + (e < 4 ? 4 * g : half + 4 * g);
    }
    { const int head = n / 192, j = n - head * 192; if (j < 128) return n; const int jj = j - 128, g = jj >> 3, e = jj & 7; return head * 192 + 128 + (e < 4 ? 4 * g : 32 + 4 * g); }
}
__device__ __forceinline__ void tr_item(const float* __restrict__ src, int Nsrc, int K, bf16_t* __restrict__ dst, int k0, int n0, int kind, int coff,
                                        const float* __restrict__ gain, const float* __restrict__ gain2, LAS unsigned* scr, int lane) {
    const int nl = 4 * (lane & 15), ks = lane >> 4;
    const int sq = src_quad(kind, n0 + nl, coff);
#pragma unroll 4
    for (int r = 0; r < 16; ++r) {
        const int k = k0 + 8 * r + 2 * ks;
        f32x4 a = (f32x4){0.f, 0.f, 0.f, 0.f}, b = a;
        if (sq >= 0) { a = *(const f32x4*)(src + (size_t)k * Nsrc + sq); b = *(const f32x4*)(src + (size_t)(k + 1) * Nsrc + sq); }
        if (gain) { const float ga = (gain2 && k >= 1024) ? gain2[k - 1024] : gain[k], gb = (gain2 && k + 1 >= 1024) ? gain2[k + 1 - 1024] : gain[k + 1]; a *= ga; b *= gb; }
#pragma unroll
        for (int j = 0; j < 4; ++j) scr[(nl + j) * 65 + 4 * r + ks] = cvt_pk_bf16(a[j], b[j]);
    }
    asm volatile("s_waitcnt lgkmcnt(0)" ::: "memory");
#pragma unroll 4
    for (int it = 0; it < 16; ++it) {
        const int row = it * 4 + (lane >> 4), ch = lane & 15;
        const LAS unsigned* p = scr + row * 65 + 4 * ch;
        u32x4 w; w.x = p[0]; w.y = p[1]; w.z = p[2]; w.w = p[3];
        *(u32x4*)(dst + (size_t)(n0 + row) * K + k0 + 8 * ch) = w;
    }
    asm volatile("s_waitcnt lgkmcnt(0)" ::: "memory");
}
__device__ __forceinline__ void tr_item8(const float* __restrict__ src, int Nsrc, int K, unsigned char* __restrict__ dst, int k0, int n0, int scol, float scale, LAS unsigned* scr, int lane) {
    const int nl = 4 * (lane & 15), ks = lane >> 4;
#pragma unroll 4
    for (int r = 0; r < 16; ++r) {
        const int k = k0 + 16 * r + 4 * ks; const float* p = src + (size_t)k * Nsrc + scol + nl;
        const f32x4 a = *(const f32x4*)p * scale, b = *(const f32x4*)(p + Nsrc) * scale, c = *(const f32x4*)(p + 2 * (size_t)Nsrc) * scale, d = *(const f32x4*)(p + 3 * (size_t)Nsrc) * scale;
#pragma unroll
        for (int j = 0; j < 4; ++j) scr[(nl + j) * 65 + 4 * r + ks] = pk_fp8x4(a[j], b[j], c[j], d[j]);
    }
    asm volatile("s_waitcnt lgkmcnt(0)" ::: "memory");
#pragma unroll 4
    for (int it = 0; it < 16; ++it) {
        const int row = it * 4 + (lane >> 4), ch = lane & 15;
        const LAS unsigned* p = scr + row * 65 + 4 * ch;
        u32x4 w; w.x = p[0]; w.y = p[1]; w.z = p[2]; w.w = p[3];
        *(u32x4*)(dst + (size_t)(n0 + row) * K + k0 + 16 * ch) = w;
    }
    asm volatile("s_waitcnt lgkmcnt(0)" ::: "memory");
}
__device__ __forceinline__ void tr_item6(const float* __restrict__ src, int Nsrc, unsigned char* __restrict__ dst, int t, int n0, int scol, LAS unsigned* scr, int lane) {
    const int nl = 4 * (lane & 15), ks = lane >> 4;
    f32x4 a[16], b[16];
#pragma unroll
    for (int r = 0; r < 16; ++r) {
        const int kk = 8 * r + 2 * ks, k = 16 * t + 256 * (kk >> 4) + (kk & 15); const float* p = src + (size_t)k * Nsrc + scol + nl;
        a[r] = __builtin_nontemporal_load((const f32x4*)p); b[r] = __builtin_nontemporal_load((const f32x4*)(p + Nsrc));
    }
#pragma unroll
    for (int r = 0; r < 16; ++r) {
#pragma unroll
        for (int j = 0; j < 4; ++j) scr[(nl + j) * 65 + 4 * r + ks] = cvt_pk_bf16(a[r][j], b[r][j]);
    }
    asm volatile("s_waitcnt lgkmcnt(0)" ::: "memory");
#pragma unroll 1
    for (int it = 0; it < 4; ++it) {
        const int pidx = it * 64 + lane, n = pidx >> 2, g = pidx & 3;
        const LAS unsigned* p = scr + n * 65 + 2 * g;
        f32x16 lo, hi;
#pragma unroll
        for (int j = 0; j < 8; ++j) { const unsigned d0 = p[8 * j], d1 = p[8 * j + 1];
            const float x0 = __uint_as_float(d0 << 16), x1 = __uint_as_float(d0 & 0xffff0000u), x2 = __uint_as_float(d1 << 16), x3 = __uint_as_float(d1 & 0xffff0000u);
            if (j < 4) { lo[4 * j] = x0; lo[4 * j + 1] = x1; lo[4 * j + 2] = x2; lo[4 * j + 3] = x3; } else { hi[4 * (j - 4)] = x0; hi[4 * (j - 4) + 1] = x1; hi[4 * (j - 4) + 2] = x2; hi[4 * (j - 4) + 3] = x3; } }
        unsigned sb; const u32x6 q = mx6_block(lo, hi, sb);
        unsigned char* o = dst + (size_t)(n0 + n) * 2048 + t * 128 + 16 * g;
        *(u32x4*)o = (u32x4){q[0], q[1], q[2], q[3]}; *(u32x4*)(o + 64) = (u32x4){q[4], q[5], sb, 0u};
    }
    asm volatile("s_waitcnt lgkmcnt(0)" ::: "memory");
}
__device__ __forceinline__ void tr_item6c(const float* __restrict__ src, int Nsrc, int K, unsigned char* __restrict__ dst, int t, int n0, LAS unsigned* scr, int lane) {
    const int nl = 4 * (lane & 15), ks = lane >> 4;
    f32x4 a[16], b[16];
#pragma unroll
    for (int r = 0; r < 16; ++r) {
        const int k = 128 * t + 8 * r + 2 * ks; const float* p = src + (size_t)k * Nsrc + n0 + nl;
        a[r] = __builtin_nontemporal_load((const f32x4*)p); b[r] = __builtin_nontemporal_load((const f32x4*)(p + Nsrc));
    }
#pragma unroll
    for (int r = 0; r < 16; ++r) {
#pragma unroll
        for (int j = 0; j < 4; ++j) scr[(nl + j) * 65 + 4 * r + ks] = cvt_pk_bf16(a[r][j], b[r][j]);
    }
    asm volatile("s_waitcnt lgkmcnt(0)" ::: "memory");
#pragma unroll 1
    for (int it = 0; it < 4; ++it) {
        const int pidx = it * 64 + lane, n = pidx >> 2, g = pidx & 3;
        const LAS unsigned* p = scr + n * 65 + 16 * g;
        f32x16 lo, hi;
#pragma unroll
        for (int j = 0; j < 8; ++j) { const unsigned d0 = p[j], d1 = p[8 + j];
            lo[2 * j] = __uint_as_float(d0 << 16); lo[2 * j + 1] = __uint_as_float(d0 & 0xffff0000u); hi[2 * j] = __uint_as_float(d1 << 16); hi[2 * j + 1] = __uint_as_float(d1 & 0xffff0000u); }
        unsigned sb; const u32x6 q = mx6_block(lo, hi, sb);
        unsigned char* o = dst + (size_t)(n0 + n) * K + t * 128 + 16 * g;
        *(u32x4*)o = (u32x4){q[0], q[1], q[2], q[3]}; *(u32x4*)(o + 64) = (u32x4){q[4], q[5], sb, 0u};
    }
    asm volatile("s_waitcnt lgkmcnt(0)" ::: "memory");
}
__device__ __forceinline__ void tr_matrix6c(const float* src, int Nsrc, int K, unsigned char* dst, int Ndst, LAS unsigned* scr, int lane, int gw, int NGW, int& cursor) {
    const int nb = Ndst / 64, items = (K / 128) * nb;
    int it = (gw - (cursor % NGW) + NGW) % NGW;
    for (; it < items; it += NGW) tr_item6c(src, Nsrc, K, dst, it / nb, (it % nb) * 64, scr, lane);
    cursor += items;
}
__device__ __forceinline__ void tr_matrix6(const float* src, const float* src2, int Nsrc, unsigned char* dst, int Ndst, LAS unsigned* scr, int lane, int gw, int NGW, int& cursor) {
    const int nb = Ndst / 64, items = 16 * nb;
    int it = (gw - (cursor % NGW) + NGW) % NGW;
    for (; it < items; it += NGW) {
        const int t = it / nb, n0 = (it % nb) * 64, tile = n0 >> 8, j0 = n0 & 255;
        tr_item6(j0 < 128 ? src : src2, Nsrc, dst, t, n0, 128 * tile + (j0 & 127), scr, lane);
    }
    cursor += items;
}
__device__ __forceinline__ void tr_matrix8(const float* src, const float* src2, int Nsrc, int K, unsigned char* dst, int Ndst, int inter, float scale, LAS unsigned* scr, int lane, int gw, int NGW, int& cursor) {
    const int nb = Ndst / 64, items = (K / 256) * nb;
    int it = (gw - (cursor % NGW) + NGW) % NGW;
    for (; it < items; it += NGW) {
        const int kb = it / nb, n0 = (it % nb) * 64;
        if (inter) { const int tile = n0 >> 8, j0 = n0 & 255; tr_item8(j0 < 128 ? src : src2, Nsrc, K, dst, kb * 256, n0, 128 * tile + (j0 & 127), scale, scr, lane); }
        else tr_item8(src, Nsrc, K, dst, kb * 256, n0, n0, scale, scr, lane);
    }
    cursor += items;
}
__device__ __forceinline__ void tr_matrix(const float* src, const float* src2, int Nsrc, int K, bf16_t* dst, int Ndst, int kind, const float* gain, const float* gain2,
                                          LAS unsigned* scr, int lane, int gw, int NGW, int& cursor) {
    const int nb = Ndst / 64, items = (K / 128) * nb;
    int it = (gw - (cursor % NGW) + NGW) % NGW;
    for (; it < items; it += NGW) {
        const int kb = it / nb, n0 = (it % nb) * 64;
        if (kind == 3) { const int tile = n0 >> 8, j0 = n0 & 255; tr_item(j0 < 128 ? src : src2, Nsrc, K, dst, kb * 128, n0, 0, 128 * tile + (j0 & 127) - n0, nullptr, nullptr, scr, lane); }
        else tr_item(src, Nsrc, K, dst, kb * 128, n0, kind, 0, gain, gain2, scr, lane);
    }
    cursor += items;
}

constexpr int MOE_GU_ITEMS = 16 * (2 * FFE / 64), MOE_D_ITEMS = (FFE / 128) * (D / 64), MOE_E_ITEMS = MOE_GU_ITEMS + MOE_D_ITEMS, MOE_ITEMS = NE * MOE_E_ITEMS;
__device__ __forceinline__ void moe_conv_item(const Args& args, int j, LAS unsigned* scr, int lane) {
    const int e = j / MOE_E_ITEMS, r = j - e * MOE_E_ITEMS;
    if (r < MOE_GU_ITEMS) {
        constexpr int nb = 2 * FFE / 64;
        const int t = r / nb, n0 = (r % nb) * 64, tile = n0 >> 8, j0 = n0 & 255;
        tr_item6((j0 < 128 ? args.in[16] : args.in[17]) + (size_t)e * D * FFE, FFE, args.ws + WS_WMGU + (size_t)e * 2 * FFE * D, t, n0, 128 * tile + (j0 & 127), scr, lane);
    } else {
        const int r2 = r - MOE_GU_ITEMS, t = r2 / (D / 64), n0 = (r2 % (D / 64)) * 64;
        tr_item6c(args.in[18] + (size_t)e * FFE * D, D, FFE, args.ws + WS_WMD + (size_t)e * D * FFE, t, n0, scr, lane);
    }
}
__device__ __forceinline__ void moe_conv_burst(const Args& args, LAS unsigned char* lds, int part, int nparts) {
    const int tid = tid_opaque(), lane = tid & 63, wave = tid >> 6, gw = blockIdx.x * NWAVES + wave, NGW = gridDim.x * NWAVES;
    LAS unsigned* scr = (LAS unsigned*)(lds + wave * 16640);
    const int per = (MOE_ITEMS + NGW - 1) / NGW, i0 = per * part / nparts, i1 = per * (part + 1) / nparts;
    __syncthreads();
    for (int i = i0; i < i1; ++i) { const int j = gw + i * NGW; if (j < MOE_ITEMS) moe_conv_item(args, j, scr, lane); }
    __syncthreads();
}

__device__ __forceinline__ void ln_row(f32x4 (&v)[8], const float* __restrict__ g, const float* __restrict__ b, int lane, float& mean_o, float& rstd_o) {
    float s = 0.f;
#pragma unroll
    for (int j = 0; j < 8; ++j) s += (v[j][0] + v[j][1]) + (v[j][2] + v[j][3]);
    const float mean = wave_sum(s) * (1.f / D); float s2 = 0.f;
#pragma unroll
    for (int j = 0; j < 8; ++j) { v[j] = v[j] - mean; s2 += (v[j][0] * v[j][0] + v[j][1] * v[j][1]) + (v[j][2] * v[j][2] + v[j][3] * v[j][3]); }
    const float rstd = 1.f / sqrtf(wave_sum(s2) * (1.f / D) + LN_EPS); mean_o = mean; rstd_o = rstd;
#pragma unroll
    for (int j = 0; j < 8; ++j) { const f32x4 gg = *((const f32x4*)g + lane + 64 * j), bb = *((const f32x4*)b + lane + 64 * j); v[j] = v[j] * rstd * gg + bb; }
}

#define WSP(T, off) ((T*)(args.ws + (off)))
#define IN(k) (lo <= (k) && (k) < hi)
#define SEAM(k) do { if (IN(k) && IN((k) + 1)) { XcdBarrier b_; b_.bar = WSP(unsigned, WS_CTL) + CW_BAR; b_.x = xb_xcc_id(); b_.st = (volatile LAS unsigned*)(lds + MISC_OFF) + 8; xcd_barrier(b_); } } while (0)

__device__ __forceinline__ int moe_unit_table(const int* moemeta, int NT, LAS int* utab) {
    const int tid = tid_opaque();
    pg8::MoeOrder Mo;
#pragma unroll
    for (int e = 0; e <= NE; ++e) Mo.pb[e] = moemeta[e];
    Mo.NT = NT; Mo.G = gridDim.x; Mo.c = blockIdx.x; Mo.nwg = Mo.pb[NE] * NT;
    if (tid < 64) { pg8::Unit u; u.pm = 0; u.pn = 0; u.aux = 0; Mo.next(tid, u); utab[4 * tid] = u.pm; utab[4 * tid + 1] = u.pn; utab[4 * tid + 2] = u.aux; }
    __syncthreads();
    const int left = Mo.nwg - Mo.c; int n = left <= 0 ? 0 : (left + Mo.G - 1) / Mo.G;
    return __builtin_amdgcn_readfirstlane(n < 64 ? n : 64);
}
__device__ __forceinline__ f32x4 tail_sum(const bf16_t* yp, int t, int d, int lane, int SK) {
    f32x4 acc = {0.f, 0.f, 0.f, 0.f};
    for (int q = 0; q < SK; ++q) { const u32x2 a = *((const u32x2*)(yp + ((size_t)(q * 128 + t - 1) * 256 + (d & 255)) * 256) + lane);
        acc += (f32x4){__uint_as_float(a.x << 16), __uint_as_float(a.x & 0xffff0000u), __uint_as_float(a.y << 16), __uint_as_float(a.y & 0xffff0000u)}; }
    return acc;
}
__device__ __forceinline__ int moe_tail_split(int nwg, int G, int& Rf, int& Tn) {
    Rf = nwg / G; Tn = nwg - Rf * G;
    return Tn == 0 ? 1 : (Tn * 7 <= G ? 7 : (Tn * 4 <= G ? 4 : (Tn * 2 <= G ? 2 : 1)));
}
__device__ __forceinline__ int moe_unit_table_k(const int* moemeta, int NT, LAS int* utab, unsigned char* tailmap) {
    const int tid = tid_opaque();
    pg8::MoeOrder Mo;
#pragma unroll
    for (int e = 0; e <= NE; ++e) Mo.pb[e] = moemeta[e];
    Mo.NT = NT; Mo.G = gridDim.x; Mo.c = blockIdx.x; Mo.nwg = Mo.pb[NE] * NT;
    int Rf, Tn; const int SK = moe_tail_split(Mo.nwg, Mo.G, Rf, Tn);
    const int R = Rf < 63 ? Rf : 63;
    const bool piece = SK > 1 ? (Mo.c < Tn * SK) : (Mo.c < Tn);
    if (tid < 64) {
        long Lq = -1; int kx = 0, mark = 0;
        if (tid < R) Lq = (long)tid * Mo.G + Mo.c;
        else if (tid == R && piece) {
            if (SK == 1) Lq = (long)Rf * Mo.G + Mo.c;
            else { const int j = Mo.c / SK, q = Mo.c - j * SK; Lq = (long)Rf * Mo.G + j; kx = (1 + j) | (q << 8) | (SK << 16); mark = (q == 0) ? 1 + j : 0; }
        }
        pg8::Unit u; u.pm = 0; u.pn = 0; u.aux = 0; u.kx = 0;
        if (Lq >= 0) Mo.at(Lq, u);
        if (mark) tailmap[u.pm * 8 + u.aux] = (unsigned char)mark;
        utab[4 * tid] = u.pm; utab[4 * tid + 1] = u.pn; utab[4 * tid + 2] = u.aux; utab[4 * tid + 3] = kx;
    }
    __syncthreads();
    return __builtin_amdgcn_readfirstlane(R + (piece ? 1 : 0));
}
template <int L>
__device__ __forceinline__ void layer_phases(const Args& args, LAS unsigned char* lds, char* lds_gen, int lo, int hi) {
    constexpr int pb = 1 + 10 * L;
    if (IN(pb + 0)) {
        const int G = gridDim.x, bx = blockIdx.x;
        pg8::Gemm g{WSP(const bf16_t, WS_XB), WSP(const bf16_t, WS_WIN + L * SZ_WIN), D}; pg8::StaticOrder So; So.init(S, 2048, G, bx);
        pg8::EpiInProj E{WSP(bf16_t, WS_CQ), WSP(bf16_t, WS_CKV), WSP(bf16_t, WS_KPE), WSP(bf16_t, WS_QS), WSP(bf16_t, WS_KS), WSP(bf16_t, WS_VS), WSP(float, WS_PARTQ), WSP(float, WS_PARTKV),
                         WSP(const float, WS_COSM), WSP(const float, WS_SINM), WSP(const float, WS_COSS), WSP(const float, WS_SINS)};
        pg8::gemm_phase<pg8::EpiInProj, pg8::StaticOrder, true, true>(lds, g, So, E);
    }
    SEAM(pb + 0);
    if (IN(pb + 1)) {
        const int G = gridDim.x, bx = blockIdx.x;
        LAS int* utab = (LAS int*)(lds + MISC_OFF + 1024);
        LAS int* ucnt = (LAS int*)(lds + MISC_OFF + 1024 + 3072);
        if (tid_opaque() == 0) {
            int nl = 0, nq = 0, nk = 0;
            if (G == 256) {
                if (bx < 128) { utab[0] = bx >> 1; utab[1] = 8 + (bx & 1); utab[2] = 8 + (bx & 1); nl = 1; utab[128] = bx >> 3; utab[129] = bx & 7; utab[130] = bx & 7; nk = 1; }
                else { const int c = bx - 128;
                    for (int i = 0; i < 3; ++i) { const int u = 3 * c + i; utab[64 + 4 * i] = u / 6; utab[65 + 4 * i] = u % 6; utab[66 + 4 * i] = u % 6; }
                    nq = 3;
                    for (int i = 0; i < 3; ++i) { const int u = 128 + 3 * c + i; utab[128 + 4 * i] = u >> 3; utab[129 + 4 * i] = u & 7; utab[130 + 4 * i] = u & 7; }
                    nk = 3; }
            } else {
                for (int u = bx; u < 128 && nl < 16; u += G, ++nl) { utab[4 * nl] = u >> 1; utab[4 * nl + 1] = 8 + (u & 1); utab[4 * nl + 2] = 8 + (u & 1); }
                for (int u = bx; u < 384 && nq < 16; u += G, ++nq) { utab[64 + 4 * nq] = u / 6; utab[65 + 4 * nq] = u % 6; utab[66 + 4 * nq] = u % 6; }
                for (int u = bx; u < 512 && nk < 16; u += G, ++nk) { utab[128 + 4 * nk] = u >> 3; utab[129 + 4 * nk] = u & 7; utab[130 + 4 * nk] = u & 7; }
            }
            ucnt[0] = nl; ucnt[1] = nq; ucnt[2] = nk;
        }
        __syncthreads();
        { pg8::TableOrder To{utab, __builtin_amdgcn_readfirstlane(ucnt[0])};
          pg8::Gemm g{WSP(const bf16_t, WS_XB), WSP(const bf16_t, WS_WIN + L * SZ_WIN), D};
          pg8::EpiInProj E{WSP(bf16_t, WS_CQ), WSP(bf16_t, WS_CKV), WSP(bf16_t, WS_KPE), WSP(bf16_t, WS_QS), WSP(bf16_t, WS_KS), WSP(bf16_t, WS_VS), WSP(float, WS_PARTQ), WSP(float, WS_PARTKV),
                           WSP(const float, WS_COSM), WSP(const float, WS_SINM), WSP(const float, WS_COSS), WSP(const float, WS_SINS)};
          pg8::gemm_phase<pg8::EpiInProj, pg8::TableOrder, true, true>(lds, g, To, E); }
        { pg8::TableOrder To{utab + 64, __builtin_amdgcn_readfirstlane(ucnt[1])};
          pg8::Gemm g{WSP(const bf16_t, WS_CQ), WSP(const bf16_t, WS_WQ + L * SZ_WQ), QLORA};
          pg8::EpiQ E{WSP(bf16_t, WS_Q), WSP(const float, WS_PARTQ), WSP(const float, WS_COSM), WSP(const float, WS_SINM)};
          pg8::gemm_phase<pg8::EpiQ, pg8::TableOrder, true, true>(lds, g, To, E); }
        { pg8::TableOrder To{utab + 128, __builtin_amdgcn_readfirstlane(ucnt[2])};
          pg8::Gemm g{WSP(const bf16_t, WS_CKV), WSP(const bf16_t, WS_WKV + L * SZ_WKV), KVLORA};
          pg8::EpiKV E{WSP(bf16_t, WS_KV), WSP(const float, WS_PARTKV), WSP(unsigned char, WS_VT)};
          pg8::gemm_phase<pg8::EpiKV, pg8::TableOrder, true, true>(lds, g, To, E); }
    }
    SEAM(pb + 1);
    if (IN(pb + 2)) {
        const int G = gridDim.x, bx = blockIdx.x;
        const int slot = bx % 3; bool pending = true;
        for (int step = 0; ; ++step) {
            const int u = bx + step * G; const bool more = u < 512;
            if (pending && (step == slot || !more)) { moe_conv_burst(args, lds, L, DEPTH); pending = false; }
            if (!more) break;
            const int r = u / 256, c = u % 256, head = 4 * r + ((c & 7) >> 1), qblk = (c >> 3) + 32 * (c & 1);
            att::attn_body<192, false, QCOLS, KVCOLS, 64, S, D>(WSP(const bf16_t, WS_Q) + (size_t)qblk * 256 * QCOLS + head * 192, WSP(const bf16_t, WS_KV) + head * 256, WSP(const bf16_t, WS_KPE),
                (const bf16_t*)(args.ws + WS_VT + (size_t)head * 128 * S), WSP(bf16_t, WS_OBUF) + (size_t)qblk * 256 * D + head * 128, WSP(float, WS_PARTO) + (size_t)qblk * 256 * 16 + head, qblk * 256, 0, S / 64, SCALE_MLA, 0.f, (LAS char*)lds);
        }
        for (int u = bx; u < 512; u += G) {
            const int head = u >> 6, qblk = u & 63;
            int t0 = 4 * qblk - 2, t1 = 4 * qblk + 5; if (t0 < 0) t0 = 0; if (t1 > S / 64 - 1) t1 = S / 64 - 1;
            const float sk = (args.in[6] + L * 8)[head];
            att::attn_body<128, true, 1024, 256, 64, 256, D>(WSP(const bf16_t, WS_QS) + (size_t)qblk * 256 * 1024 + head * 128, WSP(const bf16_t, WS_KS) + (head >> 2) * 128, nullptr, WSP(const bf16_t, WS_VS) + (head >> 2) * 128,
                WSP(bf16_t, WS_OBUF) + (size_t)qblk * 256 * D + 1024 + head * 128, WSP(float, WS_PARTO) + (size_t)qblk * 256 * 16 + 8 + head, qblk * 256, t0 * 64, t1 - t0 + 1, SCALE_SWA, sk / SCALE_SWA, (LAS char*)lds);
        }
    }
    SEAM(pb + 2);
    if (IN(pb + 4)) {
        const int G = gridDim.x, bx = blockIdx.x;
        pg8::Gemm g{WSP(const bf16_t, WS_OBUF), WSP(const bf16_t, WS_WOUT + L * SZ_WOUT), D}; pg8::StaticOrder So; So.init(S, D, G, bx);
        if constexpr (L == 0) { pg8::EpiOutProj<false> E{args.in[0], WSP(float, WS_XA), WSP(const float, WS_PARTO), nullptr, nullptr, nullptr}; pg8::gemm_phase<pg8::EpiOutProj<false>, pg8::StaticOrder, true, true>(lds, g, So, E); }
        else { pg8::EpiOutProj<true> E{WSP(const float, WS_XA), WSP(float, WS_XA), WSP(const float, WS_PARTO), WSP(const float, WS_ST2), args.in[19] + (L - 1) * D, args.in[20] + (L - 1) * D};
               pg8::gemm_phase<pg8::EpiOutProj<true>, pg8::StaticOrder, true, true>(lds, g, So, E); }
    }
    SEAM(pb + 4);
    if (IN(pb + 5)) {
        const int tid = tid_opaque(), lane = tid & 63, wave = tid >> 6, G = gridDim.x, bx = blockIdx.x;
        const float* lg = args.in[10] + L * D; const float* lb = args.in[11] + L * D;
        float* XA = WSP(float, WS_XA); unsigned* X8 = WSP(unsigned, WS_X8);
        const int RPW = (S + G - 1) / G, r0 = bx * RPW, r1 = (r0 + RPW < S) ? r0 + RPW : S;
        LAS float* wr_l = (LAS float*)lds; LAS int* hist = (LAS int*)(lds + 65536);
        if (L == 1) { const float* wrg = args.in[15]; for (int i = tid; i < D * NE; i += 512) wr_l[i] = wrg[i]; if (tid < NE) hist[tid] = 0; __syncthreads(); }
        for (int row = r0 + wave; row < r1; row += NWAVES) {
            f32x4 v[8]; float* xr = XA + (size_t)row * D;
#pragma unroll
            for (int j = 0; j < 8; ++j) v[j] = *((const f32x4*)xr + lane + 64 * j);
            float mu_, rs_; ln_row(v, lg, lb, lane, mu_, rs_);
            if (lane == 0) { float* st = WSP(float, WS_ST1); st[2 * row] = mu_; st[2 * row + 1] = rs_; }
            { f32x16 lo, hi;
#pragma unroll
              for (int j = 0; j < 4; ++j)
#pragma unroll
                  for (int c = 0; c < 4; ++c) { lo[4 * j + c] = v[j][c]; hi[4 * j + c] = v[4 + j][c]; }
              unsigned sb; const u32x6 q = mx6_block(lo, hi, sb);
              unsigned char* o = (unsigned char*)X8 + (size_t)row * D + (lane >> 2) * 128 + 16 * (lane & 3);
              *(u32x4*)o = (u32x4){q[0], q[1], q[2], q[3]}; *(u32x4*)(o + 64) = (u32x4){q[4], q[5], sb, 0u}; }
            if (L == 1) {
                float q0 = 0.f, q1 = 0.f, q2 = 0.f, q3 = 0.f, q4 = 0.f, q5 = 0.f, q6 = 0.f, q7 = 0.f;
#pragma unroll
                for (int j = 0; j < 8; ++j)
#pragma unroll
                    for (int k = 0; k < 4; ++k) { const LAS f32x4* w = (const LAS f32x4*)(wr_l + (size_t)(4 * (lane + 64 * j) + k) * NE); const f32x4 w0 = w[0], w1 = w[1]; const float xv = v[j][k];
                        q0 += xv * w0[0]; q1 += xv * w0[1]; q2 += xv * w0[2]; q3 += xv * w0[3]; q4 += xv * w1[0]; q5 += xv * w1[1]; q6 += xv * w1[2]; q7 += xv * w1[3]; }
                q0 = wave_sum(q0); q1 = wave_sum(q1); q2 = wave_sum(q2); q3 = wave_sum(q3); q4 = wave_sum(q4); q5 = wave_sum(q5); q6 = wave_sum(q6); q7 = wave_sum(q7);
                int e0 = 0; float l0 = q0;
                if (q1 > l0) { l0 = q1; e0 = 1; } if (q2 > l0) { l0 = q2; e0 = 2; } if (q3 > l0) { l0 = q3; e0 = 3; } if (q4 > l0) { l0 = q4; e0 = 4; } if (q5 > l0) { l0 = q5; e0 = 5; } if (q6 > l0) { l0 = q6; e0 = 6; } if (q7 > l0) { l0 = q7; e0 = 7; }
                int e1 = -1; float l1 = -3.0e38f;
                if (e0 != 0 && q0 > l1) { l1 = q0; e1 = 0; } if (e0 != 1 && q1 > l1) { l1 = q1; e1 = 1; } if (e0 != 2 && q2 > l1) { l1 = q2; e1 = 2; } if (e0 != 3 && q3 > l1) { l1 = q3; e1 = 3; }
                if (e0 != 4 && q4 > l1) { l1 = q4; e1 = 4; } if (e0 != 5 && q5 > l1) { l1 = q5; e1 = 5; } if (e0 != 6 && q6 > l1) { l1 = q6; e1 = 6; } if (e0 != 7 && q7 > l1) { l1 = q7; e1 = 7; }
                const float t = __expf(l1 - l0), g0 = 1.0f / (1.0f + t), g1 = t / (1.0f + t);
                if (lane == 0) { int* sel = WSP(int, WS_SEL); float* gate = WSP(float, WS_GATE); sel[2 * row] = e0; sel[2 * row + 1] = e1; gate[2 * row] = g0; gate[2 * row + 1] = g1;
                    __hip_atomic_fetch_add(hist + e0, 1, __ATOMIC_RELAXED, __HIP_MEMORY_SCOPE_WORKGROUP); __hip_atomic_fetch_add(hist + e1, 1, __ATOMIC_RELAXED, __HIP_MEMORY_SCOPE_WORKGROUP); }
            }
        }
        if (L == 1) { __syncthreads(); if (tid < NE) WSP(int, WS_WGCNT)[bx * NE + tid] = hist[tid]; }
    }
    SEAM(pb + 5);
    if constexpr (L == 0) {
        if (IN(pb + 7)) {
            const int G = gridDim.x, bx = blockIdx.x;
            pg8::Gemm g{WSP(const bf16_t, WS_X8), WSP(const bf16_t, WS_WGU), D}; pg8::StaticOrder So; So.init(S, 2 * FF, G, bx);
            pg8::EpiSwiglu6 E{WSP(unsigned char, WS_H), FF};
            pg8::gemm_phase<pg8::EpiSwiglu6, pg8::StaticOrder, true, true, 2>(lds, g, So, E);
        }
        SEAM(pb + 7);
        if (IN(pb + 8)) {
            const int G = gridDim.x, bx = blockIdx.x;
            pg8::Gemm g{WSP(const bf16_t, WS_H), WSP(const bf16_t, WS_WD), FF}; pg8::StaticOrder So; So.init(S, D, G, bx);
            pg8::EpiResidLN E{WSP(const float, WS_XA), WSP(float, WS_XA), 1.0f, WSP(const float, WS_ST1), args.in[10] + L * D, args.in[11] + L * D};
            pg8::gemm_phase<pg8::EpiResidLN, pg8::StaticOrder, true, true, 2>(lds, g, So, E);
        }
        SEAM(pb + 8);
        if (IN(pb + 9)) {
            const int tid = tid_opaque(), lane = tid & 63, gw = blockIdx.x * NWAVES + (tid >> 6), NGW = gridDim.x * NWAVES;
            const float* lg = args.in[19] + L * D; const float* lb = args.in[20] + L * D; float* XA = WSP(float, WS_XA); bf16_t* XB = WSP(bf16_t, WS_XB);
            for (int row = gw; row < S; row += NGW) {
                f32x4 v[8]; float* xr = XA + (size_t)row * D;
#pragma unroll
                for (int j = 0; j < 8; ++j) v[j] = *((const f32x4*)xr + lane + 64 * j);
                float mu_, rs_; ln_row(v, lg, lb, lane, mu_, rs_);
                if (lane == 0) { float* st = WSP(float, WS_ST2); st[2 * row] = mu_; st[2 * row + 1] = rs_; }
#pragma unroll
                for (int j = 0; j < 8; ++j) *((u32x2*)(XB + (size_t)row * D) + lane + 64 * j) = pg8::pack4(v[j]);
            }
        }
        SEAM(pb + 9);
    } else {
        if (IN(pb + 6)) {
            const int tid = tid_opaque(), lane = tid & 63, wave = tid >> 6, G = gridDim.x, bx = blockIdx.x;
            const int RPW = (S + G - 1) / G, r0 = bx * RPW, r1 = (r0 + RPW < S) ? r0 + RPW : S, na = 2 * (r1 - r0);
            LAS int* tab = (LAS int*)lds;
            LAS int* basee = (LAS int*)(lds + 32768);
            LAS int* asel = (LAS int*)(lds + 33024);
            LAS int* adst = (LAS int*)(lds + 35072);
            const int* wgcnt = WSP(const int, WS_WGCNT); const int* sel = WSP(const int, WS_SEL);
            for (int i = tid; i < G * NE; i += 512) tab[i] = wgcnt[i];
            for (int i = tid; i < na; i += 512) asel[i] = sel[2 * r0 + i];
            __syncthreads();
            if (tid < NE) { int tot = 0, pre = 0; for (int w = 0; w < G; ++w) { const int c = tab[w * NE + tid]; pre += (w < bx) ? c : 0; tot += c; } basee[32 + tid] = tot; basee[40 + tid] = pre; }
            __syncthreads();
            if (tid == 0) { int p = 0; for (int e = 0; e < NE; ++e) { basee[8 + e] = p; basee[e] = 256 * p + basee[40 + e]; p += (basee[32 + e] + 255) >> 8; } basee[16] = p;
                if (bx == 0) { int* moemeta = WSP(int, WS_MOEMETA); for (int e = 0; e <= NE; ++e) moemeta[e] = basee[8 + e]; } }
            __syncthreads();
            if (tid < NE) { int rk = basee[tid]; for (int i = 0; i < na; ++i) if (asel[i] == tid) adst[i] = rk++; }
            __syncthreads();
            int* dest = WSP(int, WS_DEST); const unsigned char* X8 = WSP(const unsigned char, WS_X8); unsigned char* xs = WSP(unsigned char, WS_XS);
            for (int i = tid; i < na; i += 512) dest[2 * r0 + i] = adst[i];
            if (bx < NE) {
                const int rb = 256 * basee[8 + bx] + basee[32 + bx], re = 256 * basee[9 + bx];
                for (int i = rb * 128 + tid; i < re * 128; i += 512) ((u32x4*)xs)[i] = (u32x4){0u, 0u, 0u, 0u};
            }
            for (int a = wave; a < na; a += NWAVES) { const u32x4* s4 = (const u32x4*)(X8 + (size_t)(r0 + (a >> 1)) * D); u32x4* d4 = (u32x4*)(xs + (size_t)adst[a] * D);
#pragma unroll
                for (int j = 0; j < 2; ++j) d4[lane + 64 * j] = s4[lane + 64 * j]; }
        }
        SEAM(pb + 6);
        if (IN(pb + 7)) {
            LAS int* utab = (LAS int*)(lds + MISC_OFF + 1024);
            const int nun = moe_unit_table(WSP(const int, WS_MOEMETA), 2 * FFE / 256, utab);
            pg8::TableOrder To{utab, nun};
            pg8::Gemm g{WSP(const bf16_t, WS_XS), WSP(const bf16_t, WS_WMGU), D};
            pg8::EpiSwiglu6 E{WSP(unsigned char, WS_H), FFE};
            for (int rep = 0; rep < PROBE_MOEUP; ++rep) pg8::gemm_phase<pg8::EpiSwiglu6, pg8::TableOrder, true, true, 2>(lds, g, To, E);
        }
        SEAM(pb + 7);
        if (IN(pb + 8)) {
            LAS int* utab = (LAS int*)(lds + MISC_OFF + 1024);
            const int nun = moe_unit_table_k(WSP(const int, WS_MOEMETA), D / 256, utab, WSP(unsigned char, WS_TAILMAP));
            pg8::TableOrderK To{utab, nun};
            pg8::Gemm g{WSP(const bf16_t, WS_H), WSP(const bf16_t, WS_WMD), FFE};
            pg8::EpiBf16OutK E{WSP(bf16_t, WS_XS), WSP(bf16_t, WS_YP)};
            pg8::gemm_phase<pg8::EpiBf16OutK, pg8::TableOrderK, true, true, 2>(lds, g, To, E);
        }
        SEAM(pb + 8);
        if (IN(pb + 9)) {
            const int tid = tid_opaque(), lane = tid & 63, gw = blockIdx.x * NWAVES + (tid >> 6), NGW = gridDim.x * NWAVES;
            const float* lg = args.in[19] + L * D; const float* lb = args.in[20] + L * D;
            const int* dest = WSP(const int, WS_DEST); const float* gate = WSP(const float, WS_GATE); const float* XA = WSP(const float, WS_XA); const bf16_t* ys = WSP(const bf16_t, WS_XS);
            const float* st1 = WSP(const float, WS_ST1); const float* g1p = args.in[10] + L * D; const float* b1p = args.in[11] + L * D;
            for (int row = gw; row < S; row += NGW) {
                const int d0 = dest[2 * row], d1 = dest[2 * row + 1]; const float g0 = gate[2 * row], g1 = gate[2 * row + 1]; const float mu1 = st1[2 * row], rs1 = st1[2 * row + 1];
                f32x4 v[8]; const float* xr = XA + (size_t)row * D; const u32x2* y0 = (const u32x2*)(ys + (size_t)d0 * D); const u32x2* y1 = (const u32x2*)(ys + (size_t)d1 * D);
                const u32x2 m0 = *(const u32x2*)(WSP(const unsigned char, WS_TAILMAP) + (d0 >> 8) * 8), m1 = *(const u32x2*)(WSP(const unsigned char, WS_TAILMAP) + (d1 >> 8) * 8);
                const bool anyt = (m0.x | m0.y | m1.x | m1.y) != 0u;
#pragma unroll
                for (int j = 0; j < 8; ++j) { const f32x4 yv = *((const f32x4*)xr + lane + 64 * j); const f32x4 x = (yv - mu1) * rs1 * *((const f32x4*)g1p + lane + 64 * j) + *((const f32x4*)b1p + lane + 64 * j); const u32x2 a = y0[lane + 64 * j], b = y1[lane + 64 * j];
                    f32x4 fa = {__uint_as_float(a.x << 16), __uint_as_float(a.x & 0xffff0000u), __uint_as_float(a.y << 16), __uint_as_float(a.y & 0xffff0000u)};
                    f32x4 fb = {__uint_as_float(b.x << 16), __uint_as_float(b.x & 0xffff0000u), __uint_as_float(b.y << 16), __uint_as_float(b.y & 0xffff0000u)};
                    if (anyt) {
                        const int t0 = (int)(((j < 4 ? m0.x : m0.y) >> (8 * (j & 3))) & 255u), t1 = (int)(((j < 4 ? m1.x : m1.y) >> (8 * (j & 3))) & 255u);
                        if (t0 | t1) {
                            const int nwg_ = WSP(const int, WS_MOEMETA)[NE] * (D / 256), G_ = gridDim.x, Tn_ = nwg_ - (nwg_ / G_) * G_, SK = Tn_ * 7 <= G_ ? 7 : (Tn_ * 4 <= G_ ? 4 : 2);
                            if (t0) fa = tail_sum(WSP(const bf16_t, WS_YP), t0, d0, lane, SK);
                            if (t1) fb = tail_sum(WSP(const bf16_t, WS_YP), t1, d1, lane, SK);
                        }
                    }
                    v[j] = x * ALPHA + (fa * g0 + fb * g1); }
                float mu_, rs_; ln_row(v, lg, lb, lane, mu_, rs_);
#pragma unroll
                for (int j = 0; j < 8; ++j) *((f32x4*)(args.out + (size_t)row * D) + lane + 64 * j) = v[j];
            }
        }
    }
}

__global__ void __launch_bounds__(NWAVES * 64, 2) fwd(Args args) {
    extern __shared__ __attribute__((aligned(16))) unsigned char lds_raw[];
    LAS unsigned char* lds = (LAS unsigned char*)lds_raw;
    volatile LAS unsigned* MISC = (volatile LAS unsigned*)(lds + MISC_OFF);
    for (int u = tid_opaque(); u < (LDS_BYTES - MISC_OFF) / 4; u += NWAVES * 64) MISC[u] = 0u;
    __syncthreads();
    (void)xcd_barrier_post(WSP(unsigned, WS_CTL) + CW_BAR, MISC + 8);
    const int lo = args.ph_lo, hi = args.ph_hi;

    if (IN(0)) {
        const int tid = tid_opaque(), lane = tid & 63, wave = tid >> 6, G = gridDim.x, bx = blockIdx.x, gw = bx * NWAVES + wave, NGW = G * NWAVES;
        unsigned char* ws = args.ws;
        LAS unsigned* scr = (LAS unsigned*)(lds + wave * 16640);
        for (int rep = 0; rep < PROBE_PRO; ++rep) {
        int cursor = 0;
        for (int l = 0; l < DEPTH; ++l) {
            tr_matrix(args.in[1] + (size_t)l * D * IN_COLS, nullptr, IN_COLS, D, (bf16_t*)(ws + WS_WIN + l * SZ_WIN), IN_PAD, 1, nullptr, nullptr, scr, lane, gw, NGW, cursor);
            tr_matrix(args.in[3] + (size_t)l * QLORA * QCOLS, nullptr, QCOLS, QLORA, (bf16_t*)(ws + WS_WQ + l * SZ_WQ), QCOLS, 2, args.in[2] + l * QLORA, nullptr, scr, lane, gw, NGW, cursor);
            tr_matrix(args.in[5] + (size_t)l * KVLORA * KVCOLS, nullptr, KVCOLS, KVLORA, (bf16_t*)(ws + WS_WKV + l * SZ_WKV), KVCOLS, 0, args.in[4] + l * KVLORA, nullptr, scr, lane, gw, NGW, cursor);
            tr_matrix(args.in[9] + (size_t)l * D * D, nullptr, D, D, (bf16_t*)(ws + WS_WOUT + l * SZ_WOUT), D, 0, args.in[7] + l * 1024, args.in[8] + l * 1024, scr, lane, gw, NGW, cursor);
        }
        tr_matrix6(args.in[12], args.in[13], FF, ws + WS_WGU, 2 * FF, scr, lane, gw, NGW, cursor);
        tr_matrix6c(args.in[14], D, FF, ws + WS_WD, D, scr, lane, gw, NGW, cursor);
        { const f32x4* x4 = (const f32x4*)args.in[0]; u32x2* o2 = (u32x2*)(ws + WS_XB);
          for (size_t i = (size_t)bx * 512 + tid; i < (size_t)S * D / 4; i += (size_t)G * 512) o2[i] = pg8::pack4(x4[i]); }
        { float* coss = (float*)(ws + WS_COSS); float* sins = (float*)(ws + WS_SINS); float* cosm = (float*)(ws + WS_COSM); float* sinm = (float*)(ws + WS_SINM);
          for (int i = bx * 512 + tid; i < S * 64; i += G * 512) { const int pos = i >> 6, k = i & 63; float sn, cs; sincos_acc((float)pos * INVF[k], sn, cs); coss[i] = cs; sins[i] = sn; }
          for (int i = bx * 512 + tid; i < S * 32; i += G * 512) { const int pos = i >> 5, k = i & 31; float sn, cs; sincos_acc((float)pos * INVF[2 * k], sn, cs); cosm[i] = cs; sinm[i] = sn; } }
        }
    }
    SEAM(0);
    layer_phases<0>(args, lds, (char*)lds_raw, lo, hi);
    layer_phases<1>(args, lds, (char*)lds_raw, lo, hi);
}
#undef IN
#undef SEAM

#ifndef MK_SPLIT
#define MK_SPLIT 0
#endif
extern "C" void kernel_launch(void* const* d_in, const int* in_sizes, int n_in, void* d_out, int out_size, void* d_ws, size_t ws_size, hipStream_t stream) {
    static int grid = 0;
    if (grid == 0) {
        if (n_in != 21 || out_size != S * D || ws_size < WS_END3) { fprintf(stderr, "kernel_launch: unexpected shapes: n_in %d out %d ws %zu (need %zu)\n", n_in, out_size, ws_size, (size_t)WS_END3); grid = -1; return; }
        int dev = 0, cus = 0, per_cu = 0;
        if (hipGetDevice(&dev) != hipSuccess || hipDeviceGetAttribute(&cus, hipDeviceAttributeMultiprocessorCount, dev) != hipSuccess) { grid = -1; return; }
        if (hipFuncSetAttribute((const void*)fwd, hipFuncAttributeMaxDynamicSharedMemorySize, LDS_BYTES) != hipSuccess) { fprintf(stderr, "kernel_launch: hipFuncSetAttribute failed\n"); grid = -1; return; }
        if (hipOccupancyMaxActiveBlocksPerMultiprocessor(&per_cu, (const void*)fwd, NWAVES * 64, LDS_BYTES) != hipSuccess || per_cu < 1) fprintf(stderr, "kernel_launch: occupancy query says %d\n", per_cu);
        (void)hipGetLastError();
        grid = cus;
    }
    if (grid < 0) return;
    (void)hipMemsetAsync((char*)d_ws + WS_CTL, 0, CTL_ZERO_BYTES, stream);
    Args a{};
    for (int i = 0; i < 21; ++i) a.in[i] = (const float*)d_in[i];
    a.out = (float*)d_out; a.ws = (unsigned char*)d_ws;
#if MK_SPLIT
    for (int p = 0; p < NPHASE; ++p) { a.ph_lo = p; a.ph_hi = p + 1; hipLaunchKernelGGL(fwd, dim3(grid), dim3(NWAVES * 64), LDS_BYTES, stream, a); }
#else
    a.ph_lo = 0; a.ph_hi = NPHASE; hipLaunchKernelGGL(fwd, dim3(grid), dim3(NWAVES * 64), LDS_BYTES, stream, a);
#endif
    const hipError_t le = hipPeekAtLastError();
    if (le != hipSuccess) fprintf(stderr, "kernel_launch: launch failed: %s\n", hipGetErrorName(le));
}
```

Measured before the change: 5.373 ms.

## Compute half of MLA nope QK dot product in fp8 with separate fp8 key buffer

The MLA attention path now stores the first 64 no-position dims of each head's query and key in fp8 and the rest in bf16. Queries go into spare space in the Q row and keys into a new KN8 workspace buffer. The QK score is split into 8 bf16 MFMAs plus two extra fp8 scaled MFMAs, and the K tile pitch and global load traffic shrink. Mantissa rounding bits rise from 4 to 5 to compensate for precision. This is meant to cut attention K bandwidth and MFMA issue count, at the cost of accuracy on the scores.

```diff
diff --git a/kernel.hip b/kernel.hip
--- a/kernel.hip
+++ b/kernel.hip
@@ -57,6 +57,7 @@
 constexpr size_t WS_XS = WS_SCR, WS_H = WS_XS + (size_t)MOE_ROWS * D * 2, WS_END0 = WS_H + (size_t)MOE_ROWS * FFE, WS_END = WS_END0 > WS_ATT_END ? WS_END0 : WS_ATT_END;
 constexpr size_t WS_YP = (WS_END + 255) / 256 * 256, WS_END2 = WS_YP + (size_t)7 * 128 * 65536 * 2;
 constexpr size_t WS_VT = (WS_END2 + 255) / 256 * 256, WS_END3 = WS_VT + (size_t)8 * 128 * S;
+constexpr size_t WS_KN8 = (WS_END3 + 255) / 256 * 256, WS_END4 = WS_KN8 + (size_t)S * 512;
 constexpr size_t WS_TAILMAP = WS_CTL + 512 * 1024;
 static_assert(WS_H + (size_t)S * FF <= WS_END, "scratch union");
 static_assert(WS_WIN % 256 == 0 && WS_XA % 256 == 0 && WS_H % 256 == 0 && WS_Q % 256 == 0, "alignment");
@@ -312,7 +313,7 @@
 __device__ __forceinline__ u32x4 pack8(const f32x4 a, const f32x4 b) { u32x4 w; w.x = cvt_pk_bf16(a[0], a[1]); w.y = cvt_pk_bf16(a[2], a[3]); w.z = cvt_pk_bf16(b[0], b[1]); w.w = cvt_pk_bf16(b[2], b[3]); return w; }
 __device__ __forceinline__ u32x2 pack4(const f32x4 a) { u32x2 w; w.x = cvt_pk_bf16(a[0], a[1]); w.y = cvt_pk_bf16(a[2], a[3]); return w; }
 
-constexpr int RM_BITS = 4;
+constexpr int RM_BITS = 5;
 template <int B = RM_BITS>
 __device__ __forceinline__ f32x4 rmant(const f32x4 v) {
     f32x4 r;
@@ -384,7 +385,10 @@
 #pragma unroll
                 for (int ai = 0; ai < 2; ++ai)
 #pragma unroll
-                    for (int m = 0; m < 4; ++m) { const int row = row0 + ai * HALF + m * 16; *(u32x4*)(q + (size_t)row * QCOLS + tc0) = pack8(rmant(acc[ai][bj][m][0] * rs[ai][m]), rmant(acc[ai][bj][m][1] * rs[ai][m])); }
+                    for (int m = 0; m < 4; ++m) { const int row = row0 + ai * HALF + m * 16; const f32x4 qa = acc[ai][bj][m][0] * rs[ai][m], qb = acc[ai][bj][m][1] * rs[ai][m];
+                        if (j < 64) { u32x2 w; w.x = pk_fp8x4(qa[0], qa[1], qa[2], qa[3]); w.y = pk_fp8x4(qb[0], qb[1], qb[2], qb[3]);
+                            *(u32x2*)((unsigned char*)(q + (size_t)row * QCOLS + head * 192 + 128) + 64 + j) = w; }
+                        else *(u32x4*)(q + (size_t)row * QCOLS + tc0) = pack8(rmant(qa), rmant(qb)); }
             } else {
                 const int g = (j - 128) >> 3, col = head * 192 + 128 + 4 * g;
 #pragma unroll
@@ -401,7 +405,7 @@
 struct EpiKV {
     static constexpr int MID_T = -1;
     static constexpr bool PERM = true;
-    bf16_t* kv; const float* partkv; unsigned char* vt;
+    bf16_t* kv; const float* partkv; unsigned char* vt; unsigned char* kn8;
     __device__ __forceinline__ void operator()(const f32x4 (&acc)[2][2][4][2], const Unit& u, int wr, int wc, int fr, int fq) const {
         const int row0 = u.pm * BM + wr * 64 + fr;
 #pragma unroll
@@ -409,7 +413,9 @@
 #pragma unroll
             for (int m = 0; m < 4; ++m) { const int row = row0 + ai * HALF + m * 16; const f32x4* p = (const f32x4*)(partkv + (size_t)row * 8); const f32x4 s = p[0] + p[1];
                 const float rs = 1.0f / sqrtf(((s[0] + s[1]) + (s[2] + s[3])) * (1.0f / 256.0f) + RMS_EPS);
-                { const int col = u.aux * BM + wc * 32 + fq * 8; *(u32x4*)(kv + (size_t)row * KVCOLS + col) = pack8(rmant(acc[ai][0][m][0] * rs), rmant(acc[ai][0][m][1] * rs)); }
+                { const f32x4 ka = acc[ai][0][m][0] * rs, kb_ = acc[ai][0][m][1] * rs; const int c = wc * 32 + fq * 8;
+                  if (wc < 2) { u32x2 w; w.x = pk_fp8x4(ka[0], ka[1], ka[2], ka[3]); w.y = pk_fp8x4(kb_[0], kb_[1], kb_[2], kb_[3]); *(u32x2*)(kn8 + (size_t)row * 512 + u.aux * 64 + c) = w; }
+                  else *(u32x4*)(kv + (size_t)row * KVCOLS + u.aux * BM + c) = pack8(rmant(ka), rmant(kb_)); }
                 { const f32x4 v0 = acc[ai][1][m][0] * rs, v1 = acc[ai][1][m][1] * rs; const unsigned w0 = pk_fp8x4(v0[0], v0[1], v0[2], v0[3]), w1 = pk_fp8x4(v1[0], v1[1], v1[2], v1[3]);
                   unsigned char* o = vt + ((size_t)(u.aux * 128 + wc * 32 + fq * 8)) * S + row;
 #pragma unroll
@@ -596,35 +602,39 @@
   u32x4 w = {r0[0], r1[0], r0[1], r1[1]}; return __builtin_bit_cast(bf16x8, w);
 }
 constexpr int PD = 3;
-__device__ __forceinline__ bf16x8 kfrag(lptr kb, int n) { const int d0 = n >> 1, h = n & 1; return ldk(kb + h * (32 * 272) + d0 * 32); }
+constexpr int KP8 = 144;
+template <bool R8> __device__ __forceinline__ bf16x8 kfrag(lptr kb, int n) { const int d0 = n >> 1, h = n & 1; return R8 ? ldk(kb + h * (32 * KP8) + d0 * 32) : ldk(kb + h * (32 * 272) + d0 * 32); }
 typedef int v8i32_t __attribute__((ext_vector_type(8)));
 __device__ __forceinline__ v8i32_t cat8(const bf16x8 a, const bf16x8 b) { return __builtin_bit_cast(v8i32_t, __builtin_shufflevector(__builtin_bit_cast(u32x4, a), __builtin_bit_cast(u32x4, b), 0, 1, 2, 3, 4, 5, 6, 7)); }
 template <int NQ, bool DO_QK, bool DO_FIN>
 __device__ __forceinline__ void phaseA(f32x16& C0, f32x16& C1, const f32x16& P0, const f32x16& P1, float alphaP, float& l_reg, bf16x8 (&pa)[4],
-                                       lptr kb, lptr pb, const bf16x8 (&rq)[2], const bf16x8 (&qr)[8]) {
+                                       lptr kb, lptr nb, lptr pb, const bf16x8 (&rqn)[2], const bf16x8 (&rq)[2], const bf16x8 (&qr)[8]) {
   constexpr bool R8 = NQ > 8;
-  constexpr int NN = 16, NF = NN + (R8 ? 2 : 0);
+  constexpr int NN = R8 ? 8 : 16, NF = NN + (R8 ? 4 : 0);
   float s0 = 0.f, s1 = 0.f, s2 = 0.f, s3 = 0.f;
-  bf16x8 f[NN + PD]; bf16x8 ra[2][2]; u32x4 pw[2] = {};
+  bf16x8 f[NN + PD]; bf16x8 ra[4][2]; u32x4 pw[2] = {};
   if (DO_QK) {
 #pragma unroll
-    for (int n = 0; n < PD; ++n) f[n] = kfrag(kb, n);
+    for (int n = 0; n < PD; ++n) f[n] = kfrag<R8>(kb, n);
   }
 #pragma unroll
   for (int n = 0; n < NF; ++n) {
     if (DO_QK) {
       if (n < NN) {
-        if (n + PD < NN) f[n + PD] = kfrag(kb, n + PD);
-        if (R8) { if (n == 11) { ra[0][0] = ldk(pb); ra[0][1] = ldk(pb + 16); } if (n == 13) { ra[1][0] = ldk(pb + 32 * PPITCH); ra[1][1] = ldk(pb + 32 * PPITCH + 16); } }
-        const bf16x8 qf = qr[n >> 1];
+        if (n + PD < NN) f[n + PD] = kfrag<R8>(kb, n + PD);
+        if (R8) { if (n == 2) { ra[0][0] = ldk(nb); ra[0][1] = ldk(nb + 16); } if (n == 4) { ra[1][0] = ldk(nb + 32 * PPITCH); ra[1][1] = ldk(nb + 32 * PPITCH + 16); }
+                  if (n == 6) { ra[2][0] = ldk(pb); ra[2][1] = ldk(pb + 16); } if (n == 7) { ra[3][0] = ldk(pb + 32 * PPITCH); ra[3][1] = ldk(pb + 32 * PPITCH + 16); } }
+        const bf16x8 qf = qr[(R8 ? 4 : 0) + (n >> 1)];
         if (n == 0)            C0 = __builtin_amdgcn_mfma_f32_32x32x16_bf16(f[n], qf, f32x16{}, 0, 0, 0);
         else if (n == 1)       C1 = __builtin_amdgcn_mfma_f32_32x32x16_bf16(f[n], qf, f32x16{}, 0, 0, 0);
         else if ((n & 1) == 0) C0 = __builtin_amdgcn_mfma_f32_32x32x16_bf16(f[n], qf, C0, 0, 0, 0);
         else                   C1 = __builtin_amdgcn_mfma_f32_32x32x16_bf16(f[n], qf, C1, 0, 0, 0);
       } else if (R8) {
         const int h = n - NN;
-        if (h == 0) C0 = __builtin_amdgcn_mfma_scale_f32_32x32x64_f8f6f4(cat8(ra[0][0], ra[0][1]), cat8(rq[0], rq[1]), C0, 0, 0, 0, 0x7F7F7F7F, 0, 0x7F7F7F7F);
-        else        C1 = __builtin_amdgcn_mfma_scale_f32_32x32x64_f8f6f4(cat8(ra[1][0], ra[1][1]), cat8(rq[0], rq[1]), C1, 0, 0, 0, 0x7F7F7F7F, 0, 0x7F7F7F7F);
+        if (h == 0)      C0 = __builtin_amdgcn_mfma_scale_f32_32x32x64_f8f6f4(cat8(ra[0][0], ra[0][1]), cat8(rqn[0], rqn[1]), C0, 0, 0, 0, 0x7F7F7F7F, 0, 0x7F7F7F7F);
+        else if (h == 1) C1 = __builtin_amdgcn_mfma_scale_f32_32x32x64_f8f6f4(cat8(ra[1][0], ra[1][1]), cat8(rqn[0], rqn[1]), C1, 0, 0, 0, 0x7F7F7F7F, 0, 0x7F7F7F7F);
+        else if (h == 2) C0 = __builtin_amdgcn_mfma_scale_f32_32x32x64_f8f6f4(cat8(ra[2][0], ra[2][1]), cat8(rq[0], rq[1]), C0, 0, 0, 0, 0x7F7F7F7F, 0, 0x7F7F7F7F);
+        else             C1 = __builtin_amdgcn_mfma_scale_f32_32x32x64_f8f6f4(cat8(ra[3][0], ra[3][1]), cat8(rq[0], rq[1]), C1, 0, 0, 0, 0x7F7F7F7F, 0, 0x7F7F7F7F);
       }
     }
     if (DO_FIN) {
@@ -698,7 +708,7 @@
 }
 
 template <int DQK, bool MASK, int LDQ, int LDK, int LDP, int LDV, int LDO>
-__device__ __forceinline__ void attn_body(const bf16_t* __restrict__ Qb, const bf16_t* __restrict__ Kb, const bf16_t* __restrict__ Pb, const bf16_t* __restrict__ Vb,
+__device__ __forceinline__ void attn_body(const bf16_t* __restrict__ Qb, const bf16_t* __restrict__ Kb, const unsigned char* __restrict__ Kn8, const bf16_t* __restrict__ Pb, const bf16_t* __restrict__ Vb,
                                           bf16_t* __restrict__ Ob, float* __restrict__ ssq, int q0, int kstart, int NT, float scale, float sink_raw, LAS char* lds) {
   constexpr int NQ = DQK / 16;
   constexpr bool R8 = NQ > 8;
@@ -710,25 +720,29 @@
   const bf16_t* Qw = Qb + (long)(wid * QBLK + r32) * LDQ + hi * 8;
   LAS char* Qp = lds + OFF_QP + wid * 4096 + lane * 16;
 #pragma unroll
-  for (int d0 = 0; d0 < 8; ++d0) qr[d0] = *reinterpret_cast<const bf16x8*>(Qw + d0 * 16);
-  bf16x8 rq[2] = {};
+  for (int d0 = (NQ > 8 ? 4 : 0); d0 < 8; ++d0) qr[d0] = *reinterpret_cast<const bf16x8*>(Qw + d0 * 16);
+  bf16x8 rq[2] = {}, rqn[2] = {};
   if (NQ > 8) {
     const unsigned char* q8 = (const unsigned char*)(Qb + (long)(wid * QBLK + r32) * LDQ + 128) + hi * 32;
     rq[0] = *reinterpret_cast<const bf16x8*>(q8); rq[1] = *reinterpret_cast<const bf16x8*>(q8 + 16);
+    rqn[0] = *reinterpret_cast<const bf16x8*>(q8 + 64); rqn[1] = *reinterpret_cast<const bf16x8*>(q8 + 80);
   }
   const int sr = tid >> 4, sc = (tid & 15) * 8, vst0 = v_st(sr, sc), vst1 = v_st(32 + sr, sc);
   const int pr = tid >> 3, pc = (tid & 7) * 8;
-  const lptr kb0 = (lptr)K_lds + r32 * 272 + hi * 16, pb0 = (lptr)P_lds + r32 * PPITCH + hi * 32, vb0 = R8 ? (lptr)V_lds + r32 * VPITCH + hi * 32 : (lptr)V_lds + v_rd_base(lane);
+  LAS char* N_lds = lds + OFF_QP;
+  const lptr kb0 = R8 ? (lptr)K_lds + r32 * KP8 + hi * 16 : (lptr)K_lds + r32 * 272 + hi * 16, nb0 = (lptr)N_lds + r32 * PPITCH + hi * 32, pb0 = (lptr)P_lds + r32 * PPITCH + hi * 32, vb0 = R8 ? (lptr)V_lds + r32 * VPITCH + hi * 32 : (lptr)V_lds + v_rd_base(lane);
   const int qi = q0 + wid * QBLK + r32;
-  bf16x8 vs0, vs1, ks0, ks1; u32x2 ps0;
-  const unsigned voff0 = sr * LDV + sc, voff1 = (32 + sr) * LDV + sc, koff0 = sr * LDK + sc, koff1 = (32 + sr) * LDK + sc, poff = pr * LDP + pc, voff8 = (unsigned)(tid >> 2) * LDV + (tid & 3) * 16;
+  bf16x8 vs0, vs1, ks0, ks1; u32x2 ps0, kn0;
+  const unsigned voff0 = sr * LDV + sc, voff1 = (32 + sr) * LDV + sc, koff0 = sr * LDK + sc, koff1 = (32 + sr) * LDK + sc, poff = pr * LDP + pc, voff8 = (unsigned)(tid >> 2) * LDV + (tid & 3) * 16, koff8 = pr * LDK + 64 + pc;
 #define SLOAD(k0) do { const bf16_t* Kt = Kb + (long)(k0) * LDK; \
     if (R8) { vs0 = *reinterpret_cast<const bf16x8*>((const unsigned char*)Vb + (long)(k0) + voff8); } \
     else { const bf16_t* Vt = Vb + (long)(k0) * LDV; vs0 = *reinterpret_cast<const bf16x8*>(Vt + voff0); vs1 = *reinterpret_cast<const bf16x8*>(Vt + voff1); } \
-    ks0 = *reinterpret_cast<const bf16x8*>(Kt + koff0); ks1 = *reinterpret_cast<const bf16x8*>(Kt + koff1); \
+    if (R8) { ks0 = *reinterpret_cast<const bf16x8*>(Kt + koff8); kn0 = *reinterpret_cast<const u32x2*>(Kn8 + (long)((k0) + pr) * 512 + pc); } \
+    else { ks0 = *reinterpret_cast<const bf16x8*>(Kt + koff0); ks1 = *reinterpret_cast<const bf16x8*>(Kt + koff1); } \
     if (NQ > 8) { const unsigned char* Pt = (const unsigned char*)Pb + (long)(k0) * LDP; ps0 = *reinterpret_cast<const u32x2*>(Pt + poff); } } while (0)
 #define SWRITE(kb_, vo_) do { if (R8) { *(LAS bf16x8*)(V_lds + (vo_) + (tid >> 2) * VPITCH + (tid & 3) * 16) = vs0; } else { *(LAS bf16x8*)(V_lds + (vo_) + vst0) = vs0; *(LAS bf16x8*)(V_lds + (vo_) + vst1) = vs1; } \
-    *(LAS bf16x8*)(K_lds + (kb_) * SHM_K + sr * 272 + sc * 2) = ks0; *(LAS bf16x8*)(K_lds + (kb_) * SHM_K + (32 + sr) * 272 + sc * 2) = ks1; \
+    if (R8) { *(LAS bf16x8*)(K_lds + (kb_) * SHM_K + pr * KP8 + pc * 2) = ks0; *(LAS u32x2*)(N_lds + (kb_) * SHM_P + pr * PPITCH + pc) = kn0; } \
+    else { *(LAS bf16x8*)(K_lds + (kb_) * SHM_K + sr * 272 + sc * 2) = ks0; *(LAS bf16x8*)(K_lds + (kb_) * SHM_K + (32 + sr) * 272 + sc * 2) = ks1; } \
     if (NQ > 8) *(LAS u32x2*)(P_lds + (kb_) * SHM_P + pr * PPITCH + pc) = ps0; } while (0)
 #define SWAIT() asm volatile("s_waitcnt vmcnt(0)" ::: "memory")
 #define RESC(a) do { if (__any((a) < 1.f)) { if (R8) { _Pragma("unroll") for (int d = 0; d < 4; ++d) o[d] *= (a); } else { if (hi == 0) al_l[r32] = (a); asm volatile("s_waitcnt lgkmcnt(0)" ::: "memory"); \
@@ -738,26 +752,26 @@
   int vprev = 0, vcur = SHM_V, vnext = 2 * SHM_V;
   SLOAD(kstart); SWAIT(); SWRITE(0, 0); __syncthreads();
   SLOAD(kstart + KVBLK);
-  phaseA<NQ, true, false>(pA0, pA1, pA0, pA1, 1.f, l_reg, pa, kb0, pb0, rq, qr);
+  phaseA<NQ, true, false>(pA0, pA1, pA0, pA1, 1.f, l_reg, pa, kb0, nb0, pb0, rqn, rq, qr);
   SWAIT(); SWRITE(1, SHM_V);
   phaseB<R8, MASK, false, true>(o, pa, pA0, pA1, m_reg, alA, vb0, Cs, thr_raw, qi, kstart, hi);
   __syncthreads();
   for (int j = 1; j + 1 < NT; j += 2) {
     SBAR(); SLOAD(kstart + (j + 1) * KVBLK); SBAR();
-    phaseA<NQ, true, true>(pB0, pB1, pA0, pA1, alA, l_reg, pa, kb0 + SHM_K, pb0 + SHM_P, rq, qr);
+    phaseA<NQ, true, true>(pB0, pB1, pA0, pA1, alA, l_reg, pa, kb0 + SHM_K, nb0 + SHM_P, pb0 + SHM_P, rqn, rq, qr);
     SWAIT(); SWRITE(0, vnext);
     phaseB<R8, MASK, true, true>(o, pa, pB0, pB1, m_reg, alB, vb0 + vprev, Cs, thr_raw, qi, kstart + j * KVBLK, hi);
     RESC(alB); ROTV(); __syncthreads();
     SBAR(); if (j + 2 < NT) SLOAD(kstart + (j + 2) * KVBLK); SBAR();
-    phaseA<NQ, true, true>(pA0, pA1, pB0, pB1, alB, l_reg, pa, kb0, pb0, rq, qr);
+    phaseA<NQ, true, true>(pA0, pA1, pB0, pB1, alB, l_reg, pa, kb0, nb0, pb0, rqn, rq, qr);
     if (j + 2 < NT) { SWAIT(); SWRITE(1, vnext); }
     phaseB<R8, MASK, true, true>(o, pa, pA0, pA1, m_reg, alA, vb0 + vprev, Cs, thr_raw, qi, kstart + (j + 1) * KVBLK, hi);
     RESC(alA); ROTV(); __syncthreads();
   }
-  SBAR(); phaseA<NQ, true, true>(pB0, pB1, pA0, pA1, alA, l_reg, pa, kb0 + SHM_K, pb0 + SHM_P, rq, qr);
+  SBAR(); phaseA<NQ, true, true>(pB0, pB1, pA0, pA1, alA, l_reg, pa, kb0 + SHM_K, nb0 + SHM_P, pb0 + SHM_P, rqn, rq, qr);
   phaseB<R8, MASK, true, true>(o, pa, pB0, pB1, m_reg, alB, vb0 + vprev, Cs, thr_raw, qi, kstart + (NT - 1) * KVBLK, hi);
   RESC(alB); ROTV();
-  phaseA<NQ, false, true>(pA0, pA1, pB0, pB1, alB, l_reg, pa, kb0, pb0, rq, qr);
+  phaseA<NQ, false, true>(pA0, pA1, pB0, pB1, alB, l_reg, pa, kb0, nb0, pb0, rqn, rq, qr);
   phaseB<R8, MASK, true, false>(o, pa, pA0, pA1, m_reg, alA, vb0 + vprev, Cs, thr_raw, qi, 0, hi);
   if (R8) {
     const float rl = __builtin_amdgcn_rcpf(l_reg); float sq = 0.f; bf16_t* Orow = Ob + (long)(wid * QBLK + r32) * LDO + 4 * hi;
@@ -1104,7 +1118,7 @@
           pg8::gemm_phase<pg8::EpiQ, pg8::TableOrder, true, true>(lds, g, To, E); }
         { pg8::TableOrder To{utab + 128, __builtin_amdgcn_readfirstlane(ucnt[2])};
           pg8::Gemm g{WSP(const bf16_t, WS_CKV), WSP(const bf16_t, WS_WKV + L * SZ_WKV), KVLORA};
-          pg8::EpiKV E{WSP(bf16_t, WS_KV), WSP(const float, WS_PARTKV), WSP(unsigned char, WS_VT)};
+          pg8::EpiKV E{WSP(bf16_t, WS_KV), WSP(const float, WS_PARTKV), WSP(unsigned char, WS_VT), WSP(unsigned char, WS_KN8)};
           pg8::gemm_phase<pg8::EpiKV, pg8::TableOrder, true, true>(lds, g, To, E); }
     }
     SEAM(pb + 1);
@@ -1116,14 +1130,14 @@
             if (pending && (step == slot || !more)) { moe_conv_burst(args, lds, L, DEPTH); pending = false; }
             if (!more) break;
             const int r = u / 256, c = u % 256, head = 4 * r + ((c & 7) >> 1), qblk = (c >> 3) + 32 * (c & 1);
-            att::attn_body<192, false, QCOLS, KVCOLS, 64, S, D>(WSP(const bf16_t, WS_Q) + (size_t)qblk * 256 * QCOLS + head * 192, WSP(const bf16_t, WS_KV) + head * 256, WSP(const bf16_t, WS_KPE),
+            att::attn_body<192, false, QCOLS, KVCOLS, 64, S, D>(WSP(const bf16_t, WS_Q) + (size_t)qblk * 256 * QCOLS + head * 192, WSP(const bf16_t, WS_KV) + head * 256, WSP(const unsigned char, WS_KN8) + head * 64, WSP(const bf16_t, WS_KPE),
                 (const bf16_t*)(args.ws + WS_VT + (size_t)head * 128 * S), WSP(bf16_t, WS_OBUF) + (size_t)qblk * 256 * D + head * 128, WSP(float, WS_PARTO) + (size_t)qblk * 256 * 16 + head, qblk * 256, 0, S / 64, SCALE_MLA, 0.f, (LAS char*)lds);
         }
         for (int u = bx; u < 512; u += G) {
             const int head = u >> 6, qblk = u & 63;
             int t0 = 4 * qblk - 2, t1 = 4 * qblk + 5; if (t0 < 0) t0 = 0; if (t1 > S / 64 - 1) t1 = S / 64 - 1;
             const float sk = (args.in[6] + L * 8)[head];
-            att::attn_body<128, true, 1024, 256, 64, 256, D>(WSP(const bf16_t, WS_QS) + (size_t)qblk * 256 * 1024 + head * 128, WSP(const bf16_t, WS_KS) + (head >> 2) * 128, nullptr, WSP(const bf16_t, WS_VS) + (head >> 2) * 128,
+            att::attn_body<128, true, 1024, 256, 64, 256, D>(WSP(const bf16_t, WS_QS) + (size_t)qblk * 256 * 1024 + head * 128, WSP(const bf16_t, WS_KS) + (head >> 2) * 128, nullptr, nullptr, WSP(const bf16_t, WS_VS) + (head >> 2) * 128,
                 WSP(bf16_t, WS_OBUF) + (size_t)qblk * 256 * D + 1024 + head * 128, WSP(float, WS_PARTO) + (size_t)qblk * 256 * 16 + 8 + head, qblk * 256, t0 * 64, t1 - t0 + 1, SCALE_SWA, sk / SCALE_SWA, (LAS char*)lds);
         }
     }
@@ -1329,7 +1343,7 @@
 extern "C" void kernel_launch(void* const* d_in, const int* in_sizes, int n_in, void* d_out, int out_size, void* d_ws, size_t ws_size, hipStream_t stream) {
     static int grid = 0;
     if (grid == 0) {
-        if (n_in != 21 || out_size != S * D || ws_size < WS_END3) { fprintf(stderr, "kernel_launch: unexpected shapes: n_in %d out %d ws %zu (need %zu)\n", n_in, out_size, ws_size, (size_t)WS_END3); grid = -1; return; }
+        if (n_in != 21 || out_size != S * D || ws_size < WS_END4) { fprintf(stderr, "kernel_launch: unexpected shapes: n_in %d out %d ws %zu (need %zu)\n", n_in, out_size, ws_size, (size_t)WS_END4); grid = -1; return; }
         int dev = 0, cus = 0, per_cu = 0;
         if (hipGetDevice(&dev) != hipSuccess || hipDeviceGetAttribute(&cus, hipDeviceAttributeMultiprocessorCount, dev) != hipSuccess) { grid = -1; return; }
         if (hipFuncSetAttribute((const void*)fwd, hipFuncAttributeMaxDynamicSharedMemorySize, LDS_BYTES) != hipSuccess) { fprintf(stderr, "kernel_launch: hipFuncSetAttribute failed\n"); grid = -1; return; }
```

After: 5.212 ms (median of 2 runs). 3.0% less time.
